# Kernel optimization log

Hardware: AMD Instinct MI355X
Metric: run time of the kernel (lower is better)

The kernel has to match this reference:

```python
"""One inference step (2 layers) of an interleaved hybrid decoder: chunked gMLP spatial-gating mixer / sliding-window GQA with attention sinks, each followed by a gated ConvFFN.

Layer i uses token mixer (i mod 2): even layers = chunked spatial gating unit (chunks of 128), odd layers = sliding-window (128) grouped-query attention with learned per-head sinks, QK-norm and rotary.
Every layer: x += mixer(rmsnorm(x)); x += convffn(rmsnorm(x)).

Inputs:
  x_prompt        (BATCH, SEQ, D_MODEL)          positions 0..SEQ-1
  x_sample        (DEC_BATCH, DEC_SEQ, D_MODEL)  positions PAST_LEN..PAST_LEN+DEC_SEQ-1
  cache_swa_k     (N_B_LAYERS, DEC_BATCH, WINDOW, N_KV_HEADS, HEAD_DIM)  keys (normed + rotary) of positions PAST_LEN-WINDOW..PAST_LEN-1
  cache_swa_v     (N_B_LAYERS, DEC_BATCH, WINDOW, N_KV_HEADS, HEAD_DIM)
  state_ffn_conv  (DEPTH, DEC_BATCH, CONV_W-1, 2*D_FF)  last up-projected rows of each ConvFFN
  then the weights.
Outputs (tuple):
  y_prompt                 (BATCH, SEQ, D_MODEL)
  y_sample                 (DEC_BATCH, DEC_SEQ, D_MODEL)
  state_sgu_v_sample       (N_A_LAYERS, DEC_BATCH, DEC_SEQ, SGU_WIDTH)  normalised v rows of the newly opened chunk
  cache_swa_k_prompt       (N_B_LAYERS, BATCH, WINDOW, N_KV_HEADS, HEAD_DIM)
  cache_swa_v_prompt       (N_B_LAYERS, BATCH, WINDOW, N_KV_HEADS, HEAD_DIM)
  cache_swa_k_sample       (N_B_LAYERS, DEC_BATCH, WINDOW, N_KV_HEADS, HEAD_DIM)  updated window buffer
  cache_swa_v_sample       (N_B_LAYERS, DEC_BATCH, WINDOW, N_KV_HEADS, HEAD_DIM)
  state_ffn_conv_prompt    (DEPTH, BATCH, CONV_W-1, 2*D_FF)
  state_ffn_conv_sample    (DEPTH, DEC_BATCH, CONV_W-1, 2*D_FF)
"""
import jax, jax.numpy as jnp
from jax import lax

D_MODEL = 1024
BATCH = 8
SEQ = 2048
DEPTH = 2
DEC_BATCH = 128
DEC_SEQ = 8
PAST_LEN = 8192

N_MIXERS = 2
N_A_LAYERS = (DEPTH + 1) // 2
N_B_LAYERS = DEPTH // 2
CHUNK = 128
SGU_WIDTH = 2 * D_MODEL
SGU_GROUPS = 8
SGU_GROUP_DIM = SGU_WIDTH // SGU_GROUPS
HEAD_DIM = 64
N_HEADS = D_MODEL // HEAD_DIM
N_KV_HEADS = 4
GQA_GROUP = N_HEADS // N_KV_HEADS
WINDOW = 128
ROPE_THETA = 10000.0
D_FF = 2816
CONV_W = 3
EPS = 1e-6


def rms_norm(x, g):
    xf = x.astype(jnp.float32)
    y = xf * lax.rsqrt(jnp.mean(xf * xf, axis=-1, keepdims=True) + EPS)
    return (y * g.astype(jnp.float32)).astype(x.dtype)


def layer_norm(x, g, b):
    xf = x.astype(jnp.float32)
    mu = jnp.mean(xf, axis=-1, keepdims=True)
    var = jnp.mean(jnp.square(xf - mu), axis=-1, keepdims=True)
    y = (xf - mu) * lax.rsqrt(var + EPS)
    return (y * g.astype(jnp.float32) + b.astype(jnp.float32)).astype(x.dtype)


def rope(x, pos):
    inv_freq = jnp.power(jnp.float32(ROPE_THETA), -jnp.arange(0, HEAD_DIM, 2, dtype=jnp.float32) / HEAD_DIM)
    ang = pos.astype(jnp.float32)[:, None] * inv_freq[None, :]
    cos = jnp.cos(ang)[None, :, None, :]
    sin = jnp.sin(ang)[None, :, None, :]
    xf = x.astype(jnp.float32)
    x1, x2 = jnp.split(xf, 2, axis=-1)
    return jnp.concatenate([x1 * cos - x2 * sin, x2 * cos + x1 * sin], axis=-1).astype(x.dtype)


def sgu_mixer(h, w_in, ln_g, ln_b, w_s, b_s, w_out):
    bsz, length, _ = h.shape
    z = jax.nn.gelu(h @ w_in)
    u, v = jnp.split(z, 2, axis=-1)
    v = layer_norm(v, ln_g, ln_b)
    n_chunks = -(-length // CHUNK)
    pad = n_chunks * CHUNK - length
    vp = jnp.pad(v, ((0, 0), (0, pad), (0, 0))).reshape(bsz, n_chunks, CHUNK, SGU_GROUPS, SGU_GROUP_DIM)
    causal = jnp.tril(jnp.ones((CHUNK, CHUNK), dtype=bool))
    w = jnp.where(causal[None], w_s, 0.0)
    mixed = jnp.einsum('gts,bnsgc->bntgc', w, vp) + b_s.T[:, :, None]
    mixed = mixed.reshape(bsz, n_chunks * CHUNK, SGU_WIDTH)[:, :length]
    return (u * mixed) @ w_out, v


def swa_project(h, w_qkv, q_norm, k_norm, pos):
    bsz, length, _ = h.shape
    qkv = h @ w_qkv
    q, k, v = jnp.split(qkv, [N_HEADS * HEAD_DIM, (N_HEADS + N_KV_HEADS) * HEAD_DIM], axis=-1)
    q = q.reshape(bsz, length, N_HEADS, HEAD_DIM)
    k = k.reshape(bsz, length, N_KV_HEADS, HEAD_DIM)
    v = v.reshape(bsz, length, N_KV_HEADS, HEAD_DIM)
    q = rope(rms_norm(q, q_norm), pos)
    k = rope(rms_norm(k, k_norm), pos)
    return q, k, v


def sink_attention(q, k, v, q_pos, k_pos, sinks):
    scale = HEAD_DIM ** -0.5
    logits = jnp.einsum('bnqkgd,bnskd->bnkgqs', q, k, preferred_element_type=jnp.float32) * scale
    rel = q_pos[:, :, None] - k_pos[:, None, :]
    valid = (rel >= 0) & (rel < WINDOW) & (k_pos[:, None, :] >= 0)
    logits = jnp.where(valid[None, :, None, None], logits, -jnp.inf)
    sink = sinks.astype(jnp.float32).reshape(1, 1, N_KV_HEADS, GQA_GROUP, 1, 1)
    m = jnp.maximum(jnp.max(logits, axis=-1, keepdims=True), sink)
    p = jnp.exp(logits - m)
    denom = jnp.sum(p, axis=-1, keepdims=True) + jnp.exp(sink - m)
    probs = (p / denom).astype(v.dtype)
    return jnp.einsum('bnkgqs,bnskd->bnqkgd', probs, v)


def swa_prompt(h, w_qkv, q_norm, k_norm, sinks, w_o):
    bsz, length, _ = h.shape
    pos = jnp.arange(length, dtype=jnp.int32)
    q, k, v = swa_project(h, w_qkv, q_norm, k_norm, pos)
    nb = length // WINDOW
    qb = q.reshape(bsz, nb, WINDOW, N_KV_HEADS, GQA_GROUP, HEAD_DIM)
    kb = k.reshape(bsz, nb, WINDOW, N_KV_HEADS, HEAD_DIM)
    vb = v.reshape(bsz, nb, WINDOW, N_KV_HEADS, HEAD_DIM)
    shift = ((0, 0), (1, 0), (0, 0), (0, 0), (0, 0))
    k_band = jnp.concatenate([jnp.pad(kb, shift)[:, :-1], kb], axis=2)
    v_band = jnp.concatenate([jnp.pad(vb, shift)[:, :-1], vb], axis=2)
    q_pos = pos.reshape(nb, WINDOW)
    k_pos = jnp.concatenate([q_pos - WINDOW, q_pos], axis=1)
    o = sink_attention(qb, k_band, v_band, q_pos, k_pos, sinks)
    y = o.reshape(bsz, length, N_HEADS * HEAD_DIM) @ w_o
    return y, k[:, -WINDOW:], v[:, -WINDOW:]


def swa_sample(h, buf_k, buf_v, w_qkv, q_norm, k_norm, sinks, w_o):
    bsz, length, _ = h.shape
    buf_len = buf_k.shape[1]
    pos = PAST_LEN + jnp.arange(length, dtype=jnp.int32)
    q, k, v = swa_project(h, w_qkv, q_norm, k_norm, pos)
    k_all = jnp.concatenate([buf_k, k], axis=1)
    v_all = jnp.concatenate([buf_v, v], axis=1)
    k_pos = jnp.concatenate([PAST_LEN - buf_len + jnp.arange(buf_len, dtype=jnp.int32), pos])
    qb = q.reshape(bsz, 1, length, N_KV_HEADS, GQA_GROUP, HEAD_DIM)
    o = sink_attention(qb, k_all[:, None], v_all[:, None], pos[None], k_pos[None], sinks)
    y = o.reshape(bsz, length, N_HEADS * HEAD_DIM) @ w_o
    return y, k_all[:, -WINDOW:], v_all[:, -WINDOW:]


def conv_ffn(h, past, norm_g, w_up, conv_w, conv_b, w_down):
    length = h.shape[1]
    a = rms_norm(h, norm_g) @ w_up
    a_ext = jnp.concatenate([past.astype(a.dtype), a], axis=1)
    c = conv_b + sum(conv_w[j] * a_ext[:, j:j + length] for j in range(CONV_W))
    gate, val = jnp.split(c, 2, axis=-1)
    y = (jax.nn.silu(gate) * val) @ w_down
    return y, a_ext[:, -(CONV_W - 1):]


def setup_inputs(seed: int = 0) -> dict:
    key = jax.random.key(seed)
    ks = jax.random.split(key, 32)
    f32 = jnp.float32
    nrm = lambda k, shape, scale: jax.random.normal(k, shape, f32) * scale
    qkv_out = (N_HEADS + 2 * N_KV_HEADS) * HEAD_DIM
    buf_len = min(WINDOW, PAST_LEN)
    return {
        'x_prompt': nrm(ks[0], (BATCH, SEQ, D_MODEL), 1.0),
        'x_sample': nrm(ks[1], (DEC_BATCH, DEC_SEQ, D_MODEL), 1.0),
        'cache_swa_k': nrm(ks[2], (N_B_LAYERS, DEC_BATCH, buf_len, N_KV_HEADS, HEAD_DIM), 1.0),
        'cache_swa_v': nrm(ks[3], (N_B_LAYERS, DEC_BATCH, buf_len, N_KV_HEADS, HEAD_DIM), 1.0),
        'state_ffn_conv': nrm(ks[4], (DEPTH, DEC_BATCH, CONV_W - 1, 2 * D_FF), 1.0),
        'mix_norm_g': 1.0 + nrm(ks[5], (DEPTH, D_MODEL), 0.02),
        'sgu_w_in': nrm(ks[6], (N_A_LAYERS, D_MODEL, 2 * SGU_WIDTH), D_MODEL ** -0.5),
        'sgu_ln_g': 1.0 + nrm(ks[7], (N_A_LAYERS, SGU_WIDTH), 0.02),
        'sgu_ln_b': nrm(ks[8], (N_A_LAYERS, SGU_WIDTH), 0.02),
        'sgu_w_s': nrm(ks[9], (N_A_LAYERS, SGU_GROUPS, CHUNK, CHUNK), CHUNK ** -0.5),
        'sgu_b_s': 1.0 + nrm(ks[10], (N_A_LAYERS, SGU_GROUPS, CHUNK), 0.1),
        'sgu_w_out': nrm(ks[11], (N_A_LAYERS, SGU_WIDTH, D_MODEL), SGU_WIDTH ** -0.5),
        'attn_w_qkv': nrm(ks[12], (N_B_LAYERS, D_MODEL, qkv_out), D_MODEL ** -0.5),
        'attn_q_norm': 1.0 + nrm(ks[13], (N_B_LAYERS, HEAD_DIM), 0.02),
        'attn_k_norm': 1.0 + nrm(ks[14], (N_B_LAYERS, HEAD_DIM), 0.02),
        'attn_sinks': nrm(ks[15], (N_B_LAYERS, N_HEADS), 1.0),
        'attn_w_o': nrm(ks[16], (N_B_LAYERS, N_HEADS * HEAD_DIM, D_MODEL), (N_HEADS * HEAD_DIM) ** -0.5),
        'ffn_norm_g': 1.0 + nrm(ks[17], (DEPTH, D_MODEL), 0.02),
        'ffn_w_up': nrm(ks[18], (DEPTH, D_MODEL, 2 * D_FF), D_MODEL ** -0.5),
        'ffn_conv_w': nrm(ks[19], (DEPTH, CONV_W, 2 * D_FF), CONV_W ** -0.5),
        'ffn_conv_b': nrm(ks[20], (DEPTH, 2 * D_FF), 0.02),
        'ffn_w_down': nrm(ks[21], (DEPTH, D_FF, D_MODEL), D_FF ** -0.5),
    }


def reference(x_prompt, x_sample, cache_swa_k, cache_swa_v, state_ffn_conv,
              mix_norm_g, sgu_w_in, sgu_ln_g, sgu_ln_b, sgu_w_s, sgu_b_s, sgu_w_out,
              attn_w_qkv, attn_q_norm, attn_k_norm, attn_sinks, attn_w_o,
              ffn_norm_g, ffn_w_up, ffn_conv_w, ffn_conv_b, ffn_w_down):
    yp, ys = x_prompt, x_sample
    sgu_v_s = []
    kp, vp, ksm, vsm = [], [], [], []
    conv_p, conv_s = [], []
    for layer in range(DEPTH):
        j = layer // N_MIXERS
        hp = rms_norm(yp, mix_norm_g[layer])
        hs = rms_norm(ys, mix_norm_g[layer])
        if layer % N_MIXERS == 0:
            sgu_args = (sgu_w_in[j], sgu_ln_g[j], sgu_ln_b[j], sgu_w_s[j], sgu_b_s[j], sgu_w_out[j])
            op, _ = sgu_mixer(hp, *sgu_args)
            os_, v_rows = sgu_mixer(hs, *sgu_args)
            sgu_v_s.append(v_rows)
        else:
            op, k_p, v_p = swa_prompt(hp, attn_w_qkv[j], attn_q_norm[j], attn_k_norm[j], attn_sinks[j], attn_w_o[j])
            os_, k_s, v_s = swa_sample(hs, cache_swa_k[j], cache_swa_v[j], attn_w_qkv[j], attn_q_norm[j],
                                       attn_k_norm[j], attn_sinks[j], attn_w_o[j])
            kp.append(k_p); vp.append(v_p); ksm.append(k_s); vsm.append(v_s)
        yp = yp + op
        ys = ys + os_
        zero_past = jnp.zeros((yp.shape[0], CONV_W - 1, 2 * D_FF), dtype=yp.dtype)
        fp, cp = conv_ffn(yp, zero_past, ffn_norm_g[layer], ffn_w_up[layer], ffn_conv_w[layer], ffn_conv_b[layer], ffn_w_down[layer])
        fs, cs = conv_ffn(ys, state_ffn_conv[layer], ffn_norm_g[layer], ffn_w_up[layer], ffn_conv_w[layer], ffn_conv_b[layer], ffn_w_down[layer])
        yp = yp + fp
        ys = ys + fs
        conv_p.append(cp); conv_s.append(cs)
    return (yp, ys, jnp.stack(sgu_v_s), jnp.stack(kp), jnp.stack(vp), jnp.stack(ksm), jnp.stack(vsm),
            jnp.stack(conv_p), jnp.stack(conv_s))
```

## Files before the change

### kernel.hip

```cpp
#include <hip/hip_runtime.h>
#include <cstdio>
#include <cstdint>

#define REP_P0 1
#define REP_P2 1
#define REP_P8 1
#define REP_P9 1
#define REP_P4 1
#define REP_P4NULL 0
#define REP_P1 1
#define REP_P3 1
#define REP_P7 1
#define PROBE_P3NULL 0
constexpr int DM = 1024, NP = 16384, NS = 1024, T = NP + NS;
constexpr int SEQ = 2048, NBP = 8, NBS = 128, DSEQ = 8, PAST = 8192;
constexpr int SW = 2048, DFF = 2816, UPW = 5632, QKVW = 1536, NH = 16, NKV = 4, HD = 64;
constexpr float EPS = 1e-6f;
constexpr float QSCALE = 0.125f * 1.4426950408889634f;
constexpr float LOG2E = 1.4426950408889634f;

constexpr size_t O_Y = 0, O_SGUV = 17825792, O_CKP = 19922944, O_CVP = 20185088, O_CKS = 20447232, O_CVS = 24641536, O_STP = 28835840, O_STS = 29016064;

constexpr size_t MiB = 1u << 20;
constexpr size_t WS_CTL = 0, CTL_ZERO_BYTES = 1 * MiB;
constexpr size_t WS_HB = 1 * MiB;
constexpr size_t WS_WSB = 7 * MiB;
constexpr size_t WS_ROPE = 7 * MiB + 256 * 1024;
constexpr size_t WS_WIN = 8 * MiB, WS_WOUT = 16 * MiB, WS_WUP0 = 20 * MiB, WS_WUP1 = 31 * MiB, WS_WDN0 = 42 * MiB, WS_WDN1 = 47 * MiB + 512 * 1024;
constexpr size_t WS_WQKV = 53 * MiB, WS_WO = 56 * MiB;
constexpr size_t WS_XB = 58 * MiB;
constexpr size_t WS_BIG = 92 * MiB;
constexpr size_t WS_U = WS_BIG, WS_V = WS_BIG + 68 * MiB;
constexpr size_t WS_G = WS_BIG;
constexpr size_t WS_QKV = WS_BIG, WS_QO = WS_BIG + 51 * MiB, WS_KN = WS_BIG + 85 * MiB, WS_VT = WS_BIG + 94 * MiB;
constexpr size_t WS_END = 256 * MiB;
constexpr int CW_BAR = 4096;
constexpr size_t CTL_LNS = 256 * 1024;
constexpr size_t CTL_RSS = 512 * 1024;

constexpr int RING_BYTES = 131072, XS_OFF = RING_BYTES, XS_BYTES = 8192, XP_OFF = XS_OFF + XS_BYTES, XP_BYTES = 5120, LDSCTL_OFF = XP_OFF + XP_BYTES, MISC_OFF = LDSCTL_OFF + 320, LDS_BYTES = 147456;
static_assert(MISC_OFF + 128 <= LDS_BYTES, "LDS map");

#define GAS __attribute__((address_space(1)))
#define LAS __attribute__((address_space(3)))
typedef unsigned short bf16;
typedef unsigned v4u __attribute__((ext_vector_type(4)));
typedef unsigned v2u __attribute__((ext_vector_type(2)));
typedef float f32x4 __attribute__((ext_vector_type(4)));
typedef float f32x2 __attribute__((ext_vector_type(2)));
typedef float f32x16 __attribute__((ext_vector_type(16)));
typedef short bf16x8 __attribute__((ext_vector_type(8)));
typedef GAS unsigned gu32;

typedef __bf16 bf16x2_hw __attribute__((ext_vector_type(2)));
__device__ __forceinline__ unsigned pk2(float lo, float hi) { const f32x2 v = {lo, hi}; return __builtin_bit_cast(unsigned, __builtin_convertvector(v, bf16x2_hw)); }
__device__ __forceinline__ unsigned f2bf(float f) { return pk2(f, 0.f) & 0xffffu; }
__device__ __forceinline__ float bflo(unsigned w) { return __uint_as_float(w << 16); }
__device__ __forceinline__ float bfhi(unsigned w) { return __uint_as_float(w & 0xffff0000u); }
__device__ __forceinline__ float bf1(bf16 x) { return __uint_as_float((unsigned)x << 16); }
__device__ __forceinline__ unsigned cvt_pk_bf16(float lo, float hi) { unsigned r; asm volatile("v_cvt_pk_bf16_f32 %0, %1, %2" : "=v"(r) : "v"(lo), "v"(hi)); return r; }
__device__ __forceinline__ float gelu_tanh(float x) {
    const float u = x * (0.7978845608f + 0.0356774081f * x * x);
    const float e = __builtin_amdgcn_exp2f(-2.885390082f * u);
    return x * __builtin_amdgcn_rcpf(1.0f + e);
}
__device__ __forceinline__ f32x2 gelu_tanh2(f32x2 x) {
    const f32x2 x2 = x * x; const f32x2 a = x * (x2 * (-0.10294323948f) + (-2.3022081983f));
    f32x2 e; e.x = __builtin_amdgcn_exp2f(a.x); e.y = __builtin_amdgcn_exp2f(a.y);
    const f32x2 d = e + 1.0f; f32x2 r; r.x = __builtin_amdgcn_rcpf(d.x); r.y = __builtin_amdgcn_rcpf(d.y);
    return x * r;
}
__device__ __forceinline__ f32x2 silu_mul2(f32x2 g, f32x2 v) {
    const f32x2 a = g * (-LOG2E); f32x2 e; e.x = __builtin_amdgcn_exp2f(a.x); e.y = __builtin_amdgcn_exp2f(a.y);
    const f32x2 d = e + 1.0f; f32x2 r; r.x = __builtin_amdgcn_rcpf(d.x); r.y = __builtin_amdgcn_rcpf(d.y);
    return (g * r) * v;
}
__device__ __forceinline__ float silu_f(float x) { return x * __builtin_amdgcn_rcpf(1.0f + __builtin_amdgcn_exp2f(-LOG2E * x)); }
__device__ __forceinline__ float dpp_shr1(float oldv, float src) {
    return __builtin_bit_cast(float, __builtin_amdgcn_update_dpp(__builtin_bit_cast(int, oldv), __builtin_bit_cast(int, src), 0x111, 0xf, 0xf, false));
}

__device__ __forceinline__ int tid_fresh() { int t = threadIdx.x; asm volatile("" : "+v"(t)); return t; }
namespace pg8 {
#define PG8_LAS __attribute__((address_space(3)))
typedef unsigned short bf16_t;
typedef unsigned u32x4 __attribute__((ext_vector_type(4)));
constexpr int BM = 256, BK = 64, HALF = 128, HTB = HALF * BK * 2, STAGE_BYTES = 8 * HTB, NXCD = 8, WGM = 8;

__host__ __device__ __forceinline__ int lds_byte(int r, int c) { const int st = (r >> 4) * 2 + (c >> 5), rr = r & 15, cc = c & 31, ob = rr * 64 + cc * 2; return st * 1024 + (ob ^ (((ob >> 9) & 1) << 5)); }
__host__ __device__ __forceinline__ void stage_rc(int b, int& R, int& C) { const int st = b / 1024, sb = b % 1024, swz = sb ^ (((sb >> 9) & 1) << 5); R = (st >> 1) * 16 + swz / 64; C = (st & 1) * 32 + (swz % 64) / 2; }
__host__ __device__ __forceinline__ int perm32(int rho) { const int n = rho >> 4, i = rho & 15; return 8 * (i >> 2) + 4 * n + (i & 3); }

struct Unit { int pm, pn; };
struct Gemm { const bf16_t* A; const bf16_t* Bt; int M, N, K; };

struct StaticOrder {
    int nM, nN, nwg, G, c;
    __host__ __device__ __forceinline__ void init(int M, int N, int G_, int c_) { nM = M / BM; nN = N / BM; nwg = nM * nN; G = G_; c = c_; }
    __host__ __device__ __forceinline__ bool next(int i, Unit& u) const {
        const long L = (long)i * G + c; if (L >= nwg) return false;
        int wgid = (int)L; { const int q = nwg / NXCD, r = nwg % NXCD, xcd = wgid % NXCD, off = wgid / NXCD; wgid = (xcd < r ? xcd * (q + 1) : r * (q + 1) + (xcd - r) * q) + off; }
        const int nig = WGM * nN, gid = wgid / nig, fm = gid * WGM, gsz = (nM - fm) < WGM ? (nM - fm) : WGM;
        u.pm = fm + ((wgid % nig) % gsz); u.pn = (wgid % nig) / gsz; return true;
    }
    __device__ __forceinline__ void a_ready(const Unit&) const {}
    __device__ __forceinline__ void done(const Unit&) const {}
};


struct EpiGelu {
    static constexpr bool FUSEX = false;
    static constexpr bool WCOL = true, PDMA = false, PERM = true, PERMA = false, RIDE = true;
    bf16_t* U; bf16_t* V; float* lnS;
    __device__ __forceinline__ void operator()(f32x4 (&acc)[2][2][4][2], const Unit& u, int wr, int wc, int fr, int fq) const {
        const bool isv = u.pn >= 8; bf16_t* base = isv ? V : U;
        const int colt = (u.pn & 7) * BM + wc * 64 + 8 * fq, row0 = u.pm * BM + wr * 64 + fr;
#pragma unroll
        for (int ai = 0; ai < 2; ++ai)
#pragma unroll
            for (int m = 0; m < 4; ++m) { const int row = row0 + ai * HALF + m * 16; bf16_t* rowp = base + (size_t)row * SW + colt; float s = 0.f, q = 0.f;
#pragma unroll
                for (int bj = 0; bj < 2; ++bj) { f32x4 v0 = acc[ai][bj][m][0], v1 = acc[ai][bj][m][1];
                    { const f32x2 a = gelu_tanh2((f32x2){v0[0], v0[1]}), b = gelu_tanh2((f32x2){v0[2], v0[3]}), c = gelu_tanh2((f32x2){v1[0], v1[1]}), d = gelu_tanh2((f32x2){v1[2], v1[3]});
                      v0 = (f32x4){a.x, a.y, b.x, b.y}; v1 = (f32x4){c.x, c.y, d.x, d.y}; }
                    if (isv) {
#pragma unroll
                        for (int x = 0; x < 4; ++x) { s += v0[x] + v1[x]; q += v0[x] * v0[x] + v1[x] * v1[x]; } }
                    u32x4 w; w.x = cvt_pk_bf16(v0[0], v0[1]); w.y = cvt_pk_bf16(v0[2], v0[3]); w.z = cvt_pk_bf16(v1[0], v1[1]); w.w = cvt_pk_bf16(v1[2], v1[3]);
                    *(u32x4*)(rowp + (bj ^ wr) * 32) = w; }
                if (isv) { s += __shfl_xor(s, 16); s += __shfl_xor(s, 32); q += __shfl_xor(q, 16); q += __shfl_xor(q, 32);
                    if (fq == 0) { atomicAdd(lnS + 2 * row, s); atomicAdd(lnS + 2 * row + 1, q); } } }
    }
    __device__ __forceinline__ void extra(const f32x4 (&ax)[2], const Unit& u, int wr, int wc, int fr, int fq) const {
        const bool isv = u.pn >= 8; bf16_t* base = isv ? V : U; const int row = NP + 16 * u.pm + fr;
        f32x4 v0 = ax[0], v1 = ax[1];
        { const f32x2 a = gelu_tanh2((f32x2){v0[0], v0[1]}), b = gelu_tanh2((f32x2){v0[2], v0[3]}), c = gelu_tanh2((f32x2){v1[0], v1[1]}), d = gelu_tanh2((f32x2){v1[2], v1[3]});
          v0 = (f32x4){a.x, a.y, b.x, b.y}; v1 = (f32x4){c.x, c.y, d.x, d.y}; }
        u32x4 w; w.x = cvt_pk_bf16(v0[0], v0[1]); w.y = cvt_pk_bf16(v0[2], v0[3]); w.z = cvt_pk_bf16(v1[0], v1[1]); w.w = cvt_pk_bf16(v1[2], v1[3]);
        *(u32x4*)(base + (size_t)row * SW + (u.pn & 7) * BM + wc * 64 + wr * 32 + 8 * fq) = w;
        if (isv) { float s = 0.f, q = 0.f;
#pragma unroll
            for (int x = 0; x < 4; ++x) { s += v0[x] + v1[x]; q += v0[x] * v0[x] + v1[x] * v1[x]; }
            s += __shfl_xor(s, 16); s += __shfl_xor(s, 32); q += __shfl_xor(q, 16); q += __shfl_xor(q, 32);
            if (fq == 0) { atomicAdd(lnS + 2 * row, s); atomicAdd(lnS + 2 * row + 1, q); } }
    }
};

template <int MODE> struct EpiResid {
    static constexpr bool WCOL = true, PDMA = false, PERM = true, PERMA = false, RIDE = true;
    const float* base_p; const float* base_s; float* out; bf16_t* XB; float* rss;
    __device__ __forceinline__ void row8(const f32x4& a0, const f32x4& a1, size_t off, bool samp, float& ss) const {
        f32x4 b0, b1;
        if (MODE == 0) { const float* bb = samp ? (base_s - (size_t)NP * DM) : base_p; b0 = *(const f32x4*)(bb + off); b1 = *(const f32x4*)(bb + off + 4); }
        else { const u32x4 r = *(const u32x4*)(XB + off); b0 = (f32x4){bflo(r.x), bfhi(r.x), bflo(r.y), bfhi(r.y)}; b1 = (f32x4){bflo(r.z), bfhi(r.z), bflo(r.w), bfhi(r.w)}; }
        const f32x4 o0 = b0 + a0, o1 = b1 + a1;
        if (MODE == 2) { *(f32x4*)(out + off) = o0; *(f32x4*)(out + off + 4) = o1; }
        else {
#pragma unroll
            for (int x = 0; x < 4; ++x) ss += o0[x] * o0[x] + o1[x] * o1[x];
            u32x4 w; w.x = cvt_pk_bf16(o0[0], o0[1]); w.y = cvt_pk_bf16(o0[2], o0[3]); w.z = cvt_pk_bf16(o1[0], o1[1]); w.w = cvt_pk_bf16(o1[2], o1[3]);
            *(u32x4*)(XB + off) = w; }
    }
    __device__ __forceinline__ void fin8(const f32x4& b0, const f32x4& b1, const f32x4& a0, const f32x4& a1, size_t off, float& ss) const {
        const f32x4 o0 = b0 + a0, o1 = b1 + a1;
        if (MODE == 2) { *(f32x4*)(out + off) = o0; *(f32x4*)(out + off + 4) = o1; }
        else {
#pragma unroll
            for (int x = 0; x < 4; ++x) ss += o0[x] * o0[x] + o1[x] * o1[x];
            u32x4 w; w.x = cvt_pk_bf16(o0[0], o0[1]); w.y = cvt_pk_bf16(o0[2], o0[3]); w.z = cvt_pk_bf16(o1[0], o1[1]); w.w = cvt_pk_bf16(o1[2], o1[3]);
            *(u32x4*)(XB + off) = w; }
    }
    static constexpr bool FUSEX = true;
    __device__ __forceinline__ void fused(f32x4 (&acc)[2][2][4][2], const f32x4 (&ax)[2], const Unit& u, int wr, int wc, int fr, int fq) const {
        const int row0 = u.pm * BM + wr * 64 + fr, col0 = u.pn * BM + wc * 64 + 8 * fq; const bool samp = u.pm >= NP / BM;
        const int rowx = NP + 16 * u.pm + fr; const size_t offx = (size_t)rowx * DM + u.pn * BM + wc * 64 + wr * 32 + 8 * fq;
        f32x4 xb0, xb1; u32x4 xraw;
        if (MODE == 0) { const float* bx_ = base_s - (size_t)NP * DM; xb0 = *(const f32x4*)(bx_ + offx); xb1 = *(const f32x4*)(bx_ + offx + 4); }
        else xraw = *(const u32x4*)(XB + offx);
#define RES_X() do { float ssx = 0.f; if (MODE != 0) { xb0 = (f32x4){bflo(xraw.x), bfhi(xraw.x), bflo(xraw.y), bfhi(xraw.y)}; xb1 = (f32x4){bflo(xraw.z), bfhi(xraw.z), bflo(xraw.w), bfhi(xraw.w)}; } \
            fin8(xb0, xb1, ax[0], ax[1], offx, ssx); if (MODE != 2) { ssx += __shfl_xor(ssx, 16); ssx += __shfl_xor(ssx, 32); if (fq == 0) atomicAdd(rss + rowx, ssx); } } while (0)
        if (MODE == 0) {
            const float* bb = samp ? (base_s - (size_t)NP * DM) : base_p;
            f32x4 rb[2][2][2][2];
#define RES_LD0(q_) do { _Pragma("unroll") for (int mm = 0; mm < 2; ++mm) _Pragma("unroll") for (int bj = 0; bj < 2; ++bj) { \
                const size_t off_ = (size_t)(row0 + ((q_) >> 1) * HALF + (((q_) & 1) * 2 + mm) * 16) * DM + col0 + (bj ^ wr) * 32; rb[(q_) & 1][mm][bj][0] = *(const f32x4*)(bb + off_); rb[(q_) & 1][mm][bj][1] = *(const f32x4*)(bb + off_ + 4); } } while (0)
            RES_LD0(0);
            RES_X();
#pragma unroll
            for (int q = 0; q < 4; ++q) { if (q + 1 < 4) RES_LD0(q + 1);
#pragma unroll
                for (int mm = 0; mm < 2; ++mm) { const int ai = q >> 1, m = (q & 1) * 2 + mm, row = row0 + ai * HALF + m * 16; const size_t off = (size_t)row * DM + col0; float ss = 0.f;
#pragma unroll
                    for (int bj = 0; bj < 2; ++bj) fin8(rb[q & 1][mm][bj][0], rb[q & 1][mm][bj][1], acc[ai][bj][m][0], acc[ai][bj][m][1], off + (bj ^ wr) * 32, ss);
                    ss += __shfl_xor(ss, 16); ss += __shfl_xor(ss, 32); if (fq == 0) atomicAdd(rss + row, ss); } }
#undef RES_LD0
        } else {
            u32x4 rb[2][4][2];
#define RES_LD1(ai_, m_) do { _Pragma("unroll") for (int bj = 0; bj < 2; ++bj) rb[ai_][m_][bj] = *(const u32x4*)(XB + (size_t)(row0 + (ai_) * HALF + (m_) * 16) * DM + col0 + (bj ^ wr) * 32); } while (0)
#pragma unroll
            for (int q = 0; q < 6; ++q) RES_LD1(q >> 2, q & 3);
            RES_X();
#pragma unroll
            for (int ai = 0; ai < 2; ++ai)
#pragma unroll
                for (int m = 0; m < 4; ++m) { const int row = row0 + ai * HALF + m * 16; const size_t off = (size_t)row * DM + col0; float ss = 0.f;
                    if (ai == 0 && m == 1) RES_LD1(1, 2);
                    if (ai == 0 && m == 2) RES_LD1(1, 3);
#pragma unroll
                    for (int bj = 0; bj < 2; ++bj) { const u32x4 r = rb[ai][m][bj];
                        fin8((f32x4){bflo(r.x), bfhi(r.x), bflo(r.y), bfhi(r.y)}, (f32x4){bflo(r.z), bfhi(r.z), bflo(r.w), bfhi(r.w)}, acc[ai][bj][m][0], acc[ai][bj][m][1], off + (bj ^ wr) * 32, ss); }
                if (MODE != 2) { ss += __shfl_xor(ss, 16); ss += __shfl_xor(ss, 32); if (fq == 0) atomicAdd(rss + row, ss); } }
        }
#undef RES_X
#undef RES_LD1
    }
    __device__ __forceinline__ void extra(const f32x4 (&ax)[2], const Unit& u, int wr, int wc, int fr, int fq) const {
        const int row = NP + 16 * u.pm + fr; const size_t off = (size_t)row * DM + u.pn * BM + wc * 64 + wr * 32 + 8 * fq; float ss = 0.f;
        row8(ax[0], ax[1], off, true, ss);
        if (MODE != 2) { ss += __shfl_xor(ss, 16); ss += __shfl_xor(ss, 32); if (fq == 0) atomicAdd(rss + row, ss); }
    }
};

struct EpiQKV {
    static constexpr bool WCOL = false, PDMA = false, PERM = true, PERMA = true, RIDE = false;
    bf16_t* QO; bf16_t* Kn; bf16_t* Vt; bf16_t* Vs; const float* rss; const float* qn; const float* kn; const f32x2* rope; float* out;
    __device__ __forceinline__ void operator()(f32x4 (&acc)[2][2][4][2], const Unit& u, int wr, int wc, int fr, int fq) const {
        const bool samp = u.pm >= NP / BM;
        if (u.pn < 5) {
            const bool isk = u.pn == 4; const float* gn = isk ? kn : qn; const float osc = isk ? 1.0f : QSCALE;
            const f32x4 gl0 = *(const f32x4*)(gn + 8 * fq), gl1 = *(const f32x4*)(gn + 8 * fq + 4), gh0 = *(const f32x4*)(gn + 32 + 8 * fq), gh1 = *(const f32x4*)(gn + 32 + 8 * fq + 4);
            const f32x4* sp = (const f32x4*)(rope + 32 + 8 * fq); const f32x4 st0 = sp[0], st1 = sp[1], st2 = sp[2], st3 = sp[3];
            f32x4 tb[2][4], r4s[2];
#define QKV_TLOAD(ai_) do { const int row0_ = u.pm * BM + (ai_) * HALF + wr * 64 + 4 * fr; r4s[ai_] = *(const f32x4*)(rss + row0_); \
                const int pi0_ = samp ? SEQ + (row0_ & 7) : (row0_ & (SEQ - 1)); const f32x4* tp_ = (const f32x4*)(rope + pi0_ * 32 + 8 * fq); \
                tb[ai_][0] = tp_[0]; tb[ai_][1] = tp_[1]; tb[ai_][2] = tp_[2]; tb[ai_][3] = tp_[3]; } while (0)
            QKV_TLOAD(0);
#pragma unroll
            for (int ai = 0; ai < 2; ++ai) { const int row0 = u.pm * BM + ai * HALF + wr * 64 + 4 * fr; const f32x4 r4 = r4s[ai];
                f32x4 t0 = tb[ai][0], t1 = tb[ai][1], t2 = tb[ai][2], t3 = tb[ai][3];
#pragma unroll
                for (int m = 0; m < 4; ++m) { const int row = row0 + m; const float rs = __builtin_amdgcn_rsqf(r4[m] * (1.0f / DM) + EPS);
                    if (ai == 0 && m == 1) QKV_TLOAD(1);
                    if (m > 0) {
#define ROT_STEP(t_, s_) do { const f32x4 o_ = t_; t_[0] = o_[0] * s_[0] - o_[1] * s_[1]; t_[1] = o_[1] * s_[0] + o_[0] * s_[1]; t_[2] = o_[2] * s_[2] - o_[3] * s_[3]; t_[3] = o_[3] * s_[2] + o_[2] * s_[3]; } while (0)
                        ROT_STEP(t0, st0); ROT_STEP(t1, st1); ROT_STEP(t2, st2); ROT_STEP(t3, st3);
#undef ROT_STEP
                    }
                    f32x4 l0 = acc[ai][0][m][0] * rs, l1 = acc[ai][0][m][1] * rs, h0 = acc[ai][1][m][0] * rs, h1 = acc[ai][1][m][1] * rs;
                    float ss = 0.f;
#pragma unroll
                    for (int x = 0; x < 4; ++x) ss += l0[x] * l0[x] + l1[x] * l1[x] + h0[x] * h0[x] + h1[x] * h1[x];
                    ss += __shfl_xor(ss, 16); ss += __shfl_xor(ss, 32);
                    const float hr = __builtin_amdgcn_rsqf(ss * (1.0f / HD) + EPS);
                    l0 = l0 * hr * gl0; l1 = l1 * hr * gl1; h0 = h0 * hr * gh0; h1 = h1 * hr * gh1;
                    f32x4 ol0, ol1, oh0, oh1;
                    ol0[0] = l0[0] * t0[0] - h0[0] * t0[1]; oh0[0] = h0[0] * t0[0] + l0[0] * t0[1]; ol0[1] = l0[1] * t0[2] - h0[1] * t0[3]; oh0[1] = h0[1] * t0[2] + l0[1] * t0[3];
                    ol0[2] = l0[2] * t1[0] - h0[2] * t1[1]; oh0[2] = h0[2] * t1[0] + l0[2] * t1[1]; ol0[3] = l0[3] * t1[2] - h0[3] * t1[3]; oh0[3] = h0[3] * t1[2] + l0[3] * t1[3];
                    ol1[0] = l1[0] * t2[0] - h1[0] * t2[1]; oh1[0] = h1[0] * t2[0] + l1[0] * t2[1]; ol1[1] = l1[1] * t2[2] - h1[1] * t2[3]; oh1[1] = h1[1] * t2[2] + l1[1] * t2[3];
                    ol1[2] = l1[2] * t3[0] - h1[2] * t3[1]; oh1[2] = h1[2] * t3[0] + l1[2] * t3[1]; ol1[3] = l1[3] * t3[2] - h1[3] * t3[3]; oh1[3] = h1[3] * t3[2] + l1[3] * t3[3];
                    u32x4 wl, wh;
                    wl.x = cvt_pk_bf16(ol0[0] * osc, ol0[1] * osc); wl.y = cvt_pk_bf16(ol0[2] * osc, ol0[3] * osc); wl.z = cvt_pk_bf16(ol1[0] * osc, ol1[1] * osc); wl.w = cvt_pk_bf16(ol1[2] * osc, ol1[3] * osc);
                    wh.x = cvt_pk_bf16(oh0[0] * osc, oh0[1] * osc); wh.y = cvt_pk_bf16(oh0[2] * osc, oh0[3] * osc); wh.z = cvt_pk_bf16(oh1[0] * osc, oh1[1] * osc); wh.w = cvt_pk_bf16(oh1[2] * osc, oh1[3] * osc);
                    { bf16_t* d = isk ? Kn + (size_t)row * 256 + wc * HD + 8 * fq : QO + (size_t)row * DM + (4 * u.pn + wc) * HD + 8 * fq; *(u32x4*)d = wl; *(u32x4*)(d + 32) = wh; }
                    if (isk) {
                        float* co = nullptr;
                        if (samp) co = out + O_CKS + (((size_t)((row - NP) >> 3) * 128 + 120 + (row & 7)) * NKV + wc) * HD + 8 * fq;
                        else if ((row & (SEQ - 1)) >= SEQ - 128) co = out + O_CKP + (((size_t)(row >> 11) * 128 + ((row & (SEQ - 1)) - (SEQ - 128))) * NKV + wc) * HD + 8 * fq;
                        if (co) { *(f32x4*)co = ol0; *(f32x4*)(co + 4) = ol1; *(f32x4*)(co + 32) = oh0; *(f32x4*)(co + 36) = oh1; } }
                } }
        } else {
            f32x4 r4v[2];
#pragma unroll
            for (int ai = 0; ai < 2; ++ai) r4v[ai] = *(const f32x4*)(rss + u.pm * BM + ai * HALF + wr * 64 + 4 * fr);
#pragma unroll
            for (int ai = 0; ai < 2; ++ai) { const int row0 = u.pm * BM + ai * HALF + wr * 64 + 4 * fr; const f32x4 r4 = r4v[ai];
                f32x4 rs4;
#pragma unroll
                for (int m = 0; m < 4; ++m) rs4[m] = __builtin_amdgcn_rsqf(r4[m] * (1.0f / DM) + EPS);
#pragma unroll
                for (int bj = 0; bj < 2; ++bj) { const int kvh = 2 * bj + (wc >> 1), d0 = 32 * (wc & 1) + 8 * fq;
                    if (!samp) { bf16_t* vp = Vt + ((size_t)((u.pm >> 3) * NKV + kvh) * HD + d0) * SEQ + (row0 & (SEQ - 1));
#pragma unroll
                        for (int n = 0; n < 2; ++n)
#pragma unroll
                            for (int x = 0; x < 4; ++x) { v2u w; w.x = cvt_pk_bf16(acc[ai][bj][0][n][x] * rs4[0], acc[ai][bj][1][n][x] * rs4[1]); w.y = cvt_pk_bf16(acc[ai][bj][2][n][x] * rs4[2], acc[ai][bj][3][n][x] * rs4[3]);
                                *(v2u*)(vp + (size_t)(4 * n + x) * SEQ) = w; }
                        if ((u.pm & 7) == 7 && ai == 1) {
#pragma unroll
                            for (int m = 0; m < 4; ++m) { float* co = out + O_CVP + (((size_t)(u.pm >> 3) * 128 + ((row0 + m) & 127)) * NKV + kvh) * HD + d0;
                                *(f32x4*)co = acc[ai][bj][m][0] * rs4[m]; *(f32x4*)(co + 4) = acc[ai][bj][m][1] * rs4[m]; } }
                    } else {
#pragma unroll
                        for (int m = 0; m < 4; ++m) { const int row = row0 + m; const f32x4 v0 = acc[ai][bj][m][0] * rs4[m], v1 = acc[ai][bj][m][1] * rs4[m];
                            u32x4 w; w.x = cvt_pk_bf16(v0[0], v0[1]); w.y = cvt_pk_bf16(v0[2], v0[3]); w.z = cvt_pk_bf16(v1[0], v1[1]); w.w = cvt_pk_bf16(v1[2], v1[3]);
                            *(u32x4*)(Vs + (size_t)(row - NP) * 256 + kvh * HD + d0) = w;
                            float* co = out + O_CVS + (((size_t)((row - NP) >> 3) * 128 + 120 + (row & 7)) * NKV + kvh) * HD + d0; *(f32x4*)co = v0; *(f32x4*)(co + 4) = v1; } } } }
        }
    }
};

struct EpiNull {
    static constexpr bool WCOL = false, PDMA = false, PERM = true, PERMA = true, RIDE = false;
    float* D;
    __device__ __forceinline__ void operator()(f32x4 (&acc)[2][2][4][2], const Unit& u, int wr, int wc, int fr, int fq) const {
        f32x4 s = (f32x4){0.f, 0.f, 0.f, 0.f};
#pragma unroll
        for (int ai = 0; ai < 2; ++ai)
#pragma unroll
            for (int bj = 0; bj < 2; ++bj)
#pragma unroll
                for (int m = 0; m < 4; ++m) { s += acc[ai][bj][m][0]; s += acc[ai][bj][m][1]; }
        D[((size_t)(u.pm * 32 + u.pn) * 8 + wr * 4 + wc) * 64 + fq * 16 + fr] = s[0] + s[1] + s[2] + s[3];
    }
};

template <bool RIDE_> struct EpiNull2 {
    static constexpr bool WCOL = false, PDMA = false, PERM = true, PERMA = false, RIDE = RIDE_;
    float* D;
    __device__ __forceinline__ void operator()(f32x4 (&acc)[2][2][4][2], const Unit& u, int wr, int wc, int fr, int fq) const {
        f32x4 s = (f32x4){0.f, 0.f, 0.f, 0.f};
#pragma unroll
        for (int ai = 0; ai < 2; ++ai)
#pragma unroll
            for (int bj = 0; bj < 2; ++bj)
#pragma unroll
                for (int m = 0; m < 4; ++m) { s += acc[ai][bj][m][0]; s += acc[ai][bj][m][1]; }
        D[((size_t)(u.pm * 32 + u.pn) * 8 + wr * 4 + wc) * 64 + fq * 16 + fr] = s[0] + s[1] + s[2] + s[3];
    }
    __device__ __forceinline__ void extra(const f32x4 (&ax)[2], const Unit& u, int wr, int wc, int fr, int fq) const {
        const f32x4 s = ax[0] + ax[1];
        D[1048576 + ((size_t)(u.pm * 32 + u.pn) * 8 + wr * 4 + wc) * 64 + fq * 16 + fr] = s[0] + s[1] + s[2] + s[3];
    }
};
struct EpiUpConv {
    static constexpr bool WCOL = false, PDMA = true, PERM = true, PERMA = true, RIDE = false;
    bf16_t* G; const float* rss; const float* cw; const float* cb; const float* past; float* HB; float* st_p; float* st_s; PG8_LAS float* xs;
    __device__ __forceinline__ void pdma(PG8_LAS unsigned char* xp, const Unit& u, int wid, int lane) const {
        if (wid < 4) { const float* src = (wid < 3 ? cw + (size_t)wid * UPW : cb) + (lane >> 5) * DFF + u.pn * HALF + (lane & 31) * 4;
            __builtin_amdgcn_global_load_lds((const unsigned*)src, (PG8_LAS unsigned*)(xp + wid * 1024), 16, 0, 0); }
        else if (wid == 4) { __builtin_amdgcn_global_load_lds((const unsigned*)(rss + u.pm * BM + lane * 4), (PG8_LAS unsigned*)(xp + 4096), 16, 0, 0); }
    }
    PG8_LAS unsigned char* xp;
    __device__ __forceinline__ void operator()(f32x4 (&acc)[2][2][4][2], const Unit& u, int wr, int wc, int fr, int fq) const {
        const bool samp = u.pm >= NP / BM;
        const int f0 = u.pn * HALF + wc * 32 + 8 * fq;
        f32x4 r4s[2];
#pragma unroll
        for (int ai = 0; ai < 2; ++ai) r4s[ai] = *(const PG8_LAS f32x4*)(xp + 4096 + (ai * HALF + wr * 64 + 4 * fr) * 4);
#pragma unroll
        for (int ai = 0; ai < 2; ++ai) { const f32x4 r4 = r4s[ai];
#pragma unroll
            for (int m = 0; m < 4; ++m) { const float rs = __builtin_amdgcn_rsqf(r4[m] * (1.0f / DM) + EPS);
#pragma unroll
                for (int bj = 0; bj < 2; ++bj) { acc[ai][bj][m][0] = acc[ai][bj][m][0] * rs; acc[ai][bj][m][1] = acc[ai][bj][m][1] * rs; } } }
        if (fr == 15) {
#pragma unroll
            for (int ai = 0; ai < 2; ++ai) { const int s = 2 * ai + wr;
#pragma unroll
                for (int bj = 0; bj < 2; ++bj)
#pragma unroll
                    for (int mm = 0; mm < 2; ++mm)
#pragma unroll
                        for (int n = 0; n < 2; ++n) *(PG8_LAS f32x4*)(xs + 4 * ((((((s * 4 + wc) * 4 + fq) * 2 + bj) * 2 + mm) * 2) + n)) = acc[ai][bj][2 + mm][n]; } }
        if (!samp) {
            if (wr == 0 && fr == 0) {
#pragma unroll
                for (int bj = 0; bj < 2; ++bj)
#pragma unroll
                    for (int mm = 0; mm < 2; ++mm)
#pragma unroll
                        for (int n = 0; n < 2; ++n) *(f32x4*)(HB + ((size_t)u.pm * 4 + mm) * UPW + bj * DFF + f0 + 4 * n) = acc[0][bj][mm][n]; }
            if (wr == 1 && fr == 15) {
#pragma unroll
                for (int bj = 0; bj < 2; ++bj)
#pragma unroll
                    for (int mm = 0; mm < 2; ++mm)
#pragma unroll
                        for (int n = 0; n < 2; ++n) { const f32x4 v = acc[1][bj][2 + mm][n]; *(f32x4*)(HB + ((size_t)u.pm * 4 + 2 + mm) * UPW + bj * DFF + f0 + 4 * n) = v;
                            if ((u.pm & 7) == 7) *(f32x4*)(st_p + ((size_t)(u.pm >> 3) * 2 + mm) * UPW + bj * DFF + f0 + 4 * n) = v; } }
        } else if (fr & 1) {
#pragma unroll
            for (int ai = 0; ai < 2; ++ai) { const int b = 32 * (u.pm - NP / BM) + 8 * (2 * ai + wr) + (fr >> 1);
#pragma unroll
                for (int bj = 0; bj < 2; ++bj)
#pragma unroll
                    for (int mm = 0; mm < 2; ++mm)
#pragma unroll
                        for (int n = 0; n < 2; ++n) *(f32x4*)(st_s + ((size_t)b * 2 + mm) * UPW + bj * DFF + f0 + 4 * n) = acc[ai][bj][2 + mm][n]; } }
        asm volatile("s_waitcnt lgkmcnt(0)" ::: "memory"); __builtin_amdgcn_s_barrier(); asm volatile("" ::: "memory");
        v2u olo[2][4];
#pragma unroll
        for (int n = 0; n < 2; ++n) {
            f32x4 w0[2], w1[2], w2[2], bb[2];
#pragma unroll
            for (int bj = 0; bj < 2; ++bj) { const int o = bj * 512 + (wc * 32 + 8 * fq + 4 * n) * 4; w0[bj] = *(const PG8_LAS f32x4*)(xp + o); w1[bj] = *(const PG8_LAS f32x4*)(xp + 1024 + o); w2[bj] = *(const PG8_LAS f32x4*)(xp + 2048 + o); bb[bj] = *(const PG8_LAS f32x4*)(xp + 3072 + o); }
#pragma unroll
            for (int ai = 0; ai < 2; ++ai) { const int s = 2 * ai + wr;
                f32x4 cc[2][4];
#pragma unroll
                for (int bj = 0; bj < 2; ++bj) {
                    f32x4 B2, B3;
                    if (s == 0) { B2 = (f32x4){0.f, 0.f, 0.f, 0.f}; B3 = B2; }
                    else { const int sp = s - 1; B2 = *(PG8_LAS f32x4*)(xs + 4 * ((((((sp * 4 + wc) * 4 + fq) * 2 + bj) * 2 + 0) * 2) + n)); B3 = *(PG8_LAS f32x4*)(xs + 4 * ((((((sp * 4 + wc) * 4 + fq) * 2 + bj) * 2 + 1) * 2) + n)); }
                    const f32x4 v0 = acc[ai][bj][0][n], v1 = acc[ai][bj][1][n], v2 = acc[ai][bj][2][n], v3 = acc[ai][bj][3][n];
                    f32x4 P2, P3;
#pragma unroll
                    for (int x = 0; x < 4; ++x) { P2[x] = dpp_shr1(B2[x], v2[x]); P3[x] = dpp_shr1(B3[x], v3[x]); }
                    cc[bj][0] = bb[bj] + w2[bj] * v0 + w1[bj] * P3 + w0[bj] * P2;
                    cc[bj][1] = bb[bj] + w2[bj] * v1 + w1[bj] * v0 + w0[bj] * P3;
                    if (samp) { const int b = 32 * (u.pm - NP / BM) + 8 * s + (fr >> 1);
                        const f32x4 S2 = *(const f32x4*)(past + ((size_t)b * 2 + 0) * UPW + bj * DFF + f0 + 4 * n), S3 = *(const f32x4*)(past + ((size_t)b * 2 + 1) * UPW + bj * DFF + f0 + 4 * n);
                        if (!(fr & 1)) { cc[bj][0] = bb[bj] + w2[bj] * v0 + w1[bj] * S3 + w0[bj] * S2; cc[bj][1] = bb[bj] + w2[bj] * v1 + w1[bj] * v0 + w0[bj] * S3; } }
                    cc[bj][2] = bb[bj] + w2[bj] * v2 + w1[bj] * v1 + w0[bj] * v0;
                    cc[bj][3] = bb[bj] + w2[bj] * v3 + w1[bj] * v2 + w0[bj] * v1; }
#pragma unroll
                for (int m = 0; m < 4; ++m) { const int row = u.pm * BM + ai * HALF + wr * 64 + 4 * fr + m;
                    const f32x2 oa = silu_mul2((f32x2){cc[0][m][0], cc[0][m][1]}, (f32x2){cc[1][m][0], cc[1][m][1]}), ob = silu_mul2((f32x2){cc[0][m][2], cc[0][m][3]}, (f32x2){cc[1][m][2], cc[1][m][3]});
                    if (n == 0) { olo[ai][m].x = cvt_pk_bf16(oa.x, oa.y); olo[ai][m].y = cvt_pk_bf16(ob.x, ob.y); }
                    else { u32x4 w; w.x = olo[ai][m].x; w.y = olo[ai][m].y; w.z = cvt_pk_bf16(oa.x, oa.y); w.w = cvt_pk_bf16(ob.x, ob.y); *(u32x4*)(G + (size_t)row * DFF + f0) = w; } } } }
    }
};

template <class Epi, class Sched, bool ALIGN_EPI = true>
__device__ __forceinline__ void gemm_phase(PG8_LAS unsigned char* lds, const Gemm g, const Sched& S, const Epi& E) {
    const int tid = tid_fresh(), wid = __builtin_amdgcn_readfirstlane(tid >> 6), lane = tid & 63, wr = wid >> 2, wc = wid & 3, fr = lane & 15, fq = lane >> 4;
    const int K = g.K, nt = K / BK;
    unsigned voffA[2], voffB[2];
#pragma unroll
    for (int i = 0; i < 2; ++i) { int R, C; stage_rc(tid * 16 + i * 8192, R, C); const int Rb = Epi::WCOL ? (64 * (R >> 5) + perm32(R & 31)) : (Epi::PERM ? ((R & ~31) + perm32(R & 31)) : R);
        const int Ra = Epi::PERMA ? ((R & 64) + 4 * (R & 15) + ((R >> 4) & 3)) : R;
        voffA[i] = (unsigned)(Ra * K + C) * 2u; voffB[i] = (unsigned)(Rb * K + C) * 2u; }
    const size_t kstep = (size_t)(BK * 2);
    const size_t hstep = (size_t)HALF * K * 2;
    const size_t tstep = 2 * hstep;
    const size_t bhstep = Epi::WCOL ? (size_t)32 * K * 2 : hstep;
    const unsigned ldsw = (unsigned)wid * 1024u;
    const int aoff = lds_byte(wr * 64 + fr, fq * 8), boff = lds_byte(wc * 32 + fr, fq * 8);
    const int bsw = Epi::RIDE ? wr : 0;
#define PG8_SA(b, h) (((b) * 2 + (h)) * HTB)
#define PG8_SB(b, h) ((4 + (b) * 2 + (h)) * HTB)
    const __amdgpu_buffer_rsrc_t rsA = __builtin_amdgcn_make_buffer_rsrc((void*)g.A, 0, 0x7ffffff0, 0x00020000), rsB = __builtin_amdgcn_make_buffer_rsrc((void*)g.Bt, 0, 0x7ffffff0, 0x00020000);
#define PG8_STAGE(bufoff, gbase, voff) do { const bool isA_ = ((const void*)(voff) == (const void*)voffA); \
        const unsigned so_ = (unsigned)((const char*)(gbase) - (isA_ ? (const char*)g.A : (const char*)g.Bt)); \
        _Pragma("unroll") for (int _i = 0; _i < 2; ++_i) { \
            if (isA_) __builtin_amdgcn_raw_ptr_buffer_load_lds(rsA, (PG8_LAS void*)(lds + (bufoff) + ldsw + _i * 8192), 16, (voff)[_i], so_, 0, 0); \
            else      __builtin_amdgcn_raw_ptr_buffer_load_lds(rsB, (PG8_LAS void*)(lds + (bufoff) + ldsw + _i * 8192), 16, (voff)[_i], so_, 0, 0); } } while (0)
#define PG8_LDA(dst, b, h) do { _Pragma("unroll") for (int m = 0; m < 4; ++m) _Pragma("unroll") for (int k = 0; k < 2; ++k) dst[m][k] = *(const PG8_LAS bf16x8*)(lds + PG8_SA(b, h) + aoff + m * 2048 + k * 1024); } while (0)
#define PG8_LDB(dst, b, h) do { _Pragma("unroll") for (int n = 0; n < 2; ++n) _Pragma("unroll") for (int k = 0; k < 2; ++k) dst[n][k] = *(const PG8_LAS bf16x8*)(lds + PG8_SB(b, 0) + ((h) ^ bsw) * HTB + boff + n * 2048 + k * 1024); } while (0)
#define PG8_MMA(ai, bj, At, Bt) do { __builtin_amdgcn_s_setprio(1); _Pragma("unroll") for (int m = 0; m < 4; ++m) _Pragma("unroll") for (int n = 0; n < 2; ++n) _Pragma("unroll") for (int k = 0; k < 2; ++k) \
        acc[ai][bj][m][n] = __builtin_amdgcn_mfma_f32_16x16x32_bf16(Bt[n][k], At[m][k], acc[ai][bj][m][n], 0, 0, 0); __builtin_amdgcn_s_setprio(0); } while (0)
#define PG8_WAIT_V(n) asm volatile("s_waitcnt vmcnt(" #n ")" ::: "memory")
#define PG8_WAIT_L(n) asm volatile("s_waitcnt lgkmcnt(" #n ")" ::: "memory")
#define PG8_BAR __builtin_amdgcn_s_barrier()
#define PG8_SCHED __builtin_amdgcn_sched_barrier(0)
    Unit cur, nxt; int ui = 0;
    if (!S.next(0, cur)) return;
    f32x4 acc[2][2][4][2];
#pragma unroll
    for (int a = 0; a < 2; ++a)
#pragma unroll
        for (int b = 0; b < 2; ++b)
#pragma unroll
            for (int m = 0; m < 4; ++m)
#pragma unroll
                for (int n = 0; n < 2; ++n) acc[a][b][m][n] = (f32x4){0.f, 0.f, 0.f, 0.f};
    bf16x8 At[4][2], B0[2][2], B1[2][2];
    const char* cA = (const char*)g.A + (size_t)cur.pm * tstep; const char* cB = (const char*)g.Bt + (size_t)cur.pn * tstep;
    f32x4 accx[2]; bf16x8 axf[2]; const unsigned xlane = (unsigned)(fr * K + 8 * fq) * 2u; unsigned xrow = 0;
#define PG8_XDMA(tile, xr) do { if (wid < 2) { const char* gp_ = (const char*)g.A + (size_t)(xr) + (size_t)(tile) * 128 + xlane + wid * 64; \
        __builtin_amdgcn_global_load_lds((const unsigned*)gp_, (PG8_LAS unsigned*)(lds + XS_OFF + ((tile) & 3) * 2048 + wid * 1024), 16, 0, 0); } } while (0)
    if constexpr (Epi::RIDE) { accx[0] = (f32x4){0.f, 0.f, 0.f, 0.f}; accx[1] = accx[0];
        xrow = (unsigned)(NP + 16 * cur.pm) * (unsigned)K * 2u; PG8_XDMA(0, xrow); PG8_XDMA(1, xrow); }
#define PG8_XMMA(Bs) do { _Pragma("unroll") for (int n = 0; n < 2; ++n) _Pragma("unroll") for (int k = 0; k < 2; ++k) accx[n] = __builtin_amdgcn_mfma_f32_16x16x32_bf16(Bs[n][k], axf[k], accx[n], 0, 0, 0); } while (0)
#define PG8_RIDE_LD(tt) do { if constexpr (Epi::RIDE) { \
        axf[0] = *(const PG8_LAS bf16x8*)(lds + XS_OFF + ((tt) & 3) * 2048 + lane * 16); axf[1] = *(const PG8_LAS bf16x8*)(lds + XS_OFF + ((tt) & 3) * 2048 + 1024 + lane * 16); } } while (0)
#define PG8_RIDE(tt) do { if constexpr (Epi::RIDE) { PG8_XMMA(B0); \
        const bool in_ = (tt) + 2 < nt; const unsigned xr_ = in_ ? xrow : (has_next ? (unsigned)(NP + 16 * nxt.pm) * (unsigned)K * 2u : xrow); const int ti_ = in_ ? (tt) + 2 : (tt) + 2 - nt; \
        PG8_XDMA(ti_, xr_); } } while (0)
    S.a_ready(cur);
    PG8_STAGE(PG8_SB(0, 0), cB, voffB); PG8_STAGE(PG8_SB(0, 1), cB + bhstep, voffB); PG8_STAGE(PG8_SA(0, 0), cA, voffA); PG8_STAGE(PG8_SA(0, 1), cA + hstep, voffA);
    if (wr == 1) PG8_BAR;
    PG8_WAIT_V(2); PG8_BAR;
    PG8_STAGE(PG8_SB(1, 0), cB + kstep, voffB); PG8_STAGE(PG8_SA(1, 0), cA + kstep, voffA); PG8_STAGE(PG8_SB(1, 1), cB + bhstep + kstep, voffB);
    PG8_WAIT_V(6); PG8_BAR;
    for (;;) {
        const bool has_next = S.next(ui + 1, nxt);
        const char* nA = has_next ? (const char*)g.A + (size_t)nxt.pm * tstep : cA; const char* nB = has_next ? (const char*)g.Bt + (size_t)nxt.pn * tstep : cB;
        for (int t = 0; t < nt; t += 2) {
            const bool last = (t == nt - 2);
            const char* a1 = cA + (size_t)(t + 1) * kstep;
            const char* a2 = last ? nA : cA + (size_t)(t + 2) * kstep; const char* b2 = last ? nB : cB + (size_t)(t + 2) * kstep;
            const char* a3 = a2 + kstep; const char* b3 = b2 + kstep;
            if (last && has_next) S.a_ready(nxt);
            if constexpr (Epi::PDMA) { if (last) E.pdma(lds + XP_OFF, cur, wid, lane); }
            PG8_LDB(B0, 0, 0); PG8_LDB(B1, 0, 1); PG8_SCHED; PG8_LDA(At, 0, 0); PG8_STAGE(PG8_SA(1, 1), a1 + hstep, voffA);
            PG8_WAIT_V(8); PG8_WAIT_L(0); PG8_BAR; PG8_MMA(0, 0, At, B0); PG8_MMA(0, 1, At, B1); PG8_BAR; PG8_SCHED;
            PG8_LDA(At, 0, 1); PG8_RIDE_LD(t); PG8_STAGE(PG8_SB(0, 0), b2, voffB); PG8_STAGE(PG8_SB(0, 1), b2 + bhstep, voffB); PG8_STAGE(PG8_SA(0, 0), a2, voffA);
            PG8_WAIT_V(8); PG8_WAIT_L(0); PG8_BAR; PG8_MMA(1, 0, At, B0); PG8_MMA(1, 1, At, B1); PG8_RIDE(t); PG8_BAR; PG8_SCHED;
            PG8_LDB(B0, 1, 0); PG8_LDB(B1, 1, 1); PG8_SCHED; PG8_LDA(At, 1, 0); PG8_STAGE(PG8_SA(0, 1), a2 + hstep, voffA);
            PG8_WAIT_V(8); PG8_WAIT_L(0); PG8_BAR; PG8_MMA(0, 0, At, B0); PG8_MMA(0, 1, At, B1); PG8_BAR; PG8_SCHED;
            PG8_LDA(At, 1, 1); PG8_RIDE_LD(t + 1); PG8_STAGE(PG8_SB(1, 0), b3, voffB); PG8_STAGE(PG8_SB(1, 1), b3 + bhstep, voffB); PG8_STAGE(PG8_SA(1, 0), a3, voffA);
            PG8_WAIT_V(8); PG8_WAIT_L(0); PG8_BAR; PG8_MMA(1, 0, At, B0); PG8_MMA(1, 1, At, B1); PG8_RIDE(t + 1); PG8_BAR; PG8_SCHED;
        }
        if constexpr (ALIGN_EPI) { if (wr == 0) PG8_BAR; }
        int fr_e = fr, fq_e = fq; asm volatile("" : "+v"(fr_e), "+v"(fq_e));
        if constexpr (Epi::RIDE) {
            if constexpr (Epi::FUSEX) E.fused(acc, accx, cur, wr, wc, fr_e, fq_e);
            else { E.extra(accx, cur, wr, wc, fr_e, fq_e); E(acc, cur, wr, wc, fr_e, fq_e); }
            accx[0] = (f32x4){0.f, 0.f, 0.f, 0.f}; accx[1] = accx[0]; if (has_next) xrow = (unsigned)(NP + 16 * nxt.pm) * (unsigned)K * 2u; }
        else E(acc, cur, wr, wc, fr_e, fq_e);
        S.done(cur);
        if (!has_next) break;
#pragma unroll
        for (int a = 0; a < 2; ++a)
#pragma unroll
            for (int b = 0; b < 2; ++b)
#pragma unroll
                for (int m = 0; m < 4; ++m)
#pragma unroll
                    for (int n = 0; n < 2; ++n) acc[a][b][m][n] = (f32x4){0.f, 0.f, 0.f, 0.f};
        cur = nxt; cA = nA; cB = nB; ++ui;
        if constexpr (ALIGN_EPI) { if (wr == 1) PG8_BAR; }
    }
    PG8_WAIT_V(0);
    if constexpr (!ALIGN_EPI) { if (wr == 0) PG8_BAR; }
    PG8_BAR;
#undef PG8_XMMA
#undef PG8_RIDE
#undef PG8_RIDE_LD
#undef PG8_XDMA
#undef PG8_SA
#undef PG8_SB
#undef PG8_STAGE
#undef PG8_LDA
#undef PG8_LDB
#undef PG8_MMA
#undef PG8_WAIT_V
#undef PG8_WAIT_L
#undef PG8_BAR
#undef PG8_SCHED
}
}

#define RLX_AGENT __ATOMIC_RELAXED, __HIP_MEMORY_SCOPE_AGENT
#define XB_TMO      128
#define XB_MISM     192
#define XB_XCNT(j)  (256  + 64 * (j))
#define XB_XSUB(j)  (1280 + 64 * (j))
#define XB_XGEN(j)  (2304 + 64 * (j))
#define XB_TOP      3328
#define XB_TOPGEN   3392
#define XCD_BAR_WORDS 3456
#define XB_SPIN_CAP (1u << 22)
__device__ __forceinline__ unsigned xb_ld(unsigned* p)              { return __hip_atomic_load(p, __ATOMIC_RELAXED, __HIP_MEMORY_SCOPE_AGENT); }
__device__ __forceinline__ unsigned xb_add(unsigned* p, unsigned v) { return __hip_atomic_fetch_add(p, v, __ATOMIC_RELAXED, __HIP_MEMORY_SCOPE_AGENT); }
__device__ __forceinline__ unsigned xb_xcc_id() { return (unsigned)__builtin_amdgcn_s_getreg((3 << 11) | 20) & 0xFu; }
#define XB_SPIN(cond, bar) do { unsigned _sp = 0; while (cond) { __builtin_amdgcn_s_sleep(1); \
    if ((++_sp & 255u) == 0u) { if (xb_ld(&(bar)[XB_TMO])) break; if (_sp > XB_SPIN_CAP) { atomicAdd(&(bar)[XB_TMO], 1u); break; } } } } while (0)
struct XcdBarrier { unsigned* bar; unsigned x; volatile LAS unsigned* st; };
__device__ __forceinline__ XcdBarrier xcd_barrier_post(unsigned* bar, volatile LAS unsigned* st) {
    XcdBarrier b; b.bar = bar; b.x = xb_xcc_id(); b.st = st;
    if (threadIdx.x == 0) { (void)xb_add(&bar[XB_XCNT(b.x)], 1u);
        if (b.x != (blockIdx.x & 7u) || gridDim.x != 256u) (void)xb_add(&bar[XB_MISM], 1u); }
    return b;
}
__device__ __forceinline__ void xcd_barrier_complete(unsigned* bar, unsigned x, unsigned& nloc, unsigned& nx) {
    const unsigned G = gridDim.x * gridDim.y * gridDim.z;
    unsigned sum, cnt, mine, sp = 0u;
    for (;;) {
        sum = 0u; cnt = 0u; mine = 0u;
#pragma unroll
        for (unsigned j = 0; j < 16; ++j) { const unsigned c = xb_ld(&bar[XB_XCNT(j)]); sum += c; cnt += (c > 0u) ? 1u : 0u; mine = (j == x) ? c : mine; }
        if (sum == G) break;
        __builtin_amdgcn_s_sleep(1);
        if ((++sp & 255u) == 0u) { if (xb_ld(&bar[XB_TMO])) break; if (sp > XB_SPIN_CAP) { atomicAdd(&bar[XB_TMO], 1u); break; } }
    }
    nloc = mine > 0u ? mine : 1u; nx = cnt > 0u ? cnt : 1u;
}
__device__ __forceinline__ void xcd_barrier(const XcdBarrier& b, bool local = false) {
    asm volatile("s_waitcnt vmcnt(0)" ::: "memory");
    __syncthreads();
    if (threadIdx.x == 0) {
        unsigned* bar = b.bar;
        __builtin_amdgcn_s_waitcnt(0);
        unsigned nloc = b.st[0], nx = b.st[1];
        if (nloc == 0u) { xcd_barrier_complete(bar, b.x, nloc, nx); b.st[0] = nloc; b.st[1] = nx; }
        const bool lt = local && b.st[2] != 0u;
        const unsigned old = xb_add(&bar[XB_XSUB(b.x)], 1u);
        const unsigned gen = old / nloc;
        if (old + 1u == (gen + 1u) * nloc) {
            if (!lt) {
                __builtin_amdgcn_fence(__ATOMIC_RELEASE, "agent");
                asm volatile("s_waitcnt vmcnt(0)" ::: "memory");
                const unsigned og = xb_add(&bar[XB_TOP], 1u);
                const unsigned tg = og / nx;
                asm volatile("buffer_inv sc1" ::: "memory");
                if (og + 1u == (tg + 1u) * nx) xb_add(&bar[XB_TOPGEN], 1u);
                else XB_SPIN(xb_ld(&bar[XB_TOPGEN]) == tg, bar);
                asm volatile("s_waitcnt vmcnt(0)" ::: "memory");
            } else asm volatile("buffer_inv sc0" ::: "memory");
            xb_add(&bar[XB_XGEN(b.x)], 1u);
            asm volatile("s_waitcnt vmcnt(0)" ::: "memory");
        } else {
            asm volatile("buffer_inv sc0" ::: "memory");
            XB_SPIN(xb_ld(&bar[XB_XGEN(b.x)]) == gen, bar);
            asm volatile("s_waitcnt vmcnt(0)" ::: "memory");
        }
    }
    __syncthreads();
}

struct Args { const float* in[22]; float* out; unsigned char* ws; };
typedef const __attribute__((address_space(4))) char* kptr_t;
__device__ __forceinline__ const void* karg(int byte_off) { kptr_t kp = (kptr_t)__builtin_amdgcn_kernarg_segment_ptr(); return *(const void* const volatile __attribute__((address_space(4)))*)(kp + byte_off); }
#define KIN(k) ((const float*)karg(8 * (k)))
#define KOUT ((float*)karg(176))
#define KWS ((unsigned char*)karg(184))
struct Frame {
    LAS unsigned char* lds; int tid, lane, wave, vcu, G;
};
__device__ __forceinline__ float wave_sum(float v) {
#pragma unroll
    for (int o = 1; o < 64; o <<= 1) v += __shfl_xor(v, o);
    return v;
}

__device__ __forceinline__ int up_row(int n) { const int f = n < DFF ? n : n - DFF; return (f >> 7) * 256 + (n < DFF ? 0 : 128) + (f & 127); }
__device__ __forceinline__ int qkv_row(int n0) { if (n0 >= 1280) return n0; const int h = n0 >> 6, half = (n0 >> 5) & 1; return (h >> 2) * 256 + half * 128 + (h & 3) * 32; }
struct TMat { const float* W; int K, N; bf16* WT; const float* gk; int rowmap; };
struct TItem { f32x4 v[8]; float gv[8]; };
__device__ __forceinline__ void titem_load(TItem& t, const TMat& m, int item, int lane) {
    const int nblk = m.N / 32, kb = item / nblk, nb = item % nblk, k0 = 64 * kb, n0 = 32 * nb;
    const int lk = lane >> 3, ln = 4 * (lane & 7);
#pragma unroll
    for (int i = 0; i < 8; ++i) t.v[i] = *(const f32x4*)(m.W + (size_t)(k0 + 8 * i + lk) * m.N + n0 + ln);
    const float* gp = m.gk ? m.gk : m.W;
#pragma unroll
    for (int i = 0; i < 8; ++i) t.gv[i] = gp[k0 + 8 * i + lk];
}
__device__ __forceinline__ void titem_finish(const TItem& t, const TMat& m, LAS float* scr, int item, int lane) {
    const int nblk = m.N / 32, kb = item / nblk, nb = item % nblk, k0 = 64 * kb, n0 = 32 * nb;
    const int lk = lane >> 3, ln = 4 * (lane & 7);
#pragma unroll
    for (int i = 0; i < 8; ++i) { const int kk = 8 * i + lk; f32x4 x = t.v[i]; x = x * (m.gk ? t.gv[i] : 1.0f);
        LAS float* d = scr + kk * 33 + ln; d[0] = x[0]; d[1] = x[1]; d[2] = x[2]; d[3] = x[3]; }
    asm volatile("s_waitcnt lgkmcnt(0)" ::: "memory");
    const int c = lane & 7; const int r0 = m.rowmap == 1 ? up_row(n0) : (m.rowmap == 2 ? qkv_row(n0) : n0);
#pragma unroll
    for (int j = 0; j < 4; ++j) { const int n = (lane >> 3) + 8 * j; const LAS float* s = scr + (8 * c) * 33 + n;
        v4u o; o.x = pk2(s[0 * 33], s[1 * 33]); o.y = pk2(s[2 * 33], s[3 * 33]); o.z = pk2(s[4 * 33], s[5 * 33]); o.w = pk2(s[6 * 33], s[7 * 33]);
        *(GAS v4u*)(m.WT + (size_t)(r0 + n) * m.K + k0 + 8 * c) = o; }
    asm volatile("s_waitcnt lgkmcnt(0)" ::: "memory");
}
__device__ const double INVF[32] = {
    1.0, 0.7498942093324559, 0.5623413251903491, 0.4216965034285822, 0.31622776601683794, 0.23713737056616552, 0.1778279410038923, 0.1333521432163324,
    0.1, 0.07498942093324558, 0.05623413251903491, 0.042169650342858224, 0.03162277660168379, 0.023713737056616554, 0.01778279410038923, 0.01333521432163324,
    0.01, 0.007498942093324558, 0.005623413251903491, 0.004216965034285823, 0.0031622776601683794, 0.0023713737056616554, 0.0017782794100389228, 0.001333521432163324,
    0.001, 0.0007498942093324559, 0.0005623413251903491, 0.00042169650342858224, 0.00031622776601683794, 0.00023713737056616554, 0.00017782794100389227, 0.0001333521432163324};


__device__ __forceinline__ int cg_total(int group) {
    constexpr int I_IN = 16 * 128, I_OUT = 32 * 32, I_UP = 16 * 176, I_DN = 44 * 32, I_QKV = 16 * 48, I_O = 16 * 32;
    return group == 0 ? I_UP + I_IN + I_OUT : (group == 1 ? I_DN + I_QKV : I_UP + I_DN + I_O);
}
__device__ __forceinline__ int cg_mat(int group, int it, TMat& m) {
    unsigned char* ws = KWS;
    constexpr int I_IN = 16 * 128, I_UP = 16 * 176, I_DN = 44 * 32;
    int r = it;
    if (group == 0) {
        if (r < I_UP) { m = TMat{KIN(18), DM, UPW, (bf16*)(ws + WS_WUP0), KIN(17), 1}; return r; } r -= I_UP;
        if (r < I_IN) { m = TMat{KIN(6), DM, 4096, (bf16*)(ws + WS_WIN), nullptr, 0}; return r; } r -= I_IN;
        m = TMat{KIN(11), SW, DM, (bf16*)(ws + WS_WOUT), nullptr, 0}; return r;
    } else if (group == 1) {
        if (r < I_DN) { m = TMat{KIN(21), DFF, DM, (bf16*)(ws + WS_WDN0), nullptr, 0}; return r; } r -= I_DN;
        m = TMat{KIN(12), DM, QKVW, (bf16*)(ws + WS_WQKV), KIN(5) + DM, 2}; return r;
    } else {
        if (r < I_UP) { m = TMat{KIN(18) + (size_t)DM * UPW, DM, UPW, (bf16*)(ws + WS_WUP1), KIN(17) + DM, 1}; return r; } r -= I_UP;
        if (r < I_DN) { m = TMat{KIN(21) + (size_t)DFF * DM, DFF, DM, (bf16*)(ws + WS_WDN1), nullptr, 0}; return r; } r -= I_DN;
        m = TMat{KIN(16), DM, DM, (bf16*)(ws + WS_WO), nullptr, 0}; return r;
    }
}
template <bool PAIR>
__device__ __forceinline__ void convert_group(int group, int w0, int nw, LAS unsigned char* lds, int wave, int lane) {
    LAS float* scr = (LAS float*)(lds + wave * 16384);
    const int total = cg_total(group);
    if (PAIR) {
        for (int it = w0; it < total; it += 2 * nw) {
            const bool hb = it + nw < total; const int itb = hb ? it + nw : it;
            TMat ma, mb; const int ra = cg_mat(group, it, ma), rb = cg_mat(group, itb, mb);
            TItem ta, tb; titem_load(ta, ma, ra, lane); titem_load(tb, mb, rb, lane);
            titem_finish(ta, ma, scr, ra, lane);
            if (hb) titem_finish(tb, mb, scr, rb, lane);
        }
    } else {
        for (int it = w0; it < total; it += nw) { TMat ma; const int ra = cg_mat(group, it, ma); TItem ta; titem_load(ta, ma, ra, lane); titem_finish(ta, ma, scr, ra, lane); }
    }
}


__device__ __forceinline__ void copy_old_cache(int i0, int i1, int t0, int nthr) {
    float* out = KOUT; const float* cache_k = KIN(2); const float* cache_v = KIN(3);
    for (int i = i0 + t0; i < i1; i += 4 * nthr) {
        f32x4 kk[4], vv[4]; size_t oo[4];
#pragma unroll
        for (int j = 0; j < 4; ++j) { int ii = i + j * nthr; if (ii >= i1) ii = i; const int c4 = ii & 63, r = ii >> 6, w = r % 120, b = r / 120; oo[j] = ((size_t)b * 128 + w) * 256 + c4 * 4;
            kk[j] = *(const f32x4*)(cache_k + oo[j] + 8 * 256); vv[j] = *(const f32x4*)(cache_v + oo[j] + 8 * 256); }
#pragma unroll
        for (int j = 0; j < 4; ++j) { *(f32x4*)(out + O_CKS + oo[j]) = kk[j]; *(f32x4*)(out + O_CVS + oo[j]) = vv[j]; } }
}
constexpr int COPY_ITEMS = NBS * 120 * 64, COPY_SPLIT = (COPY_ITEMS / 10) * 6;

__device__ __forceinline__ int crow(int r, int hi) { return (r & 3) + 8 * (r >> 2) + 4 * hi; }
__device__ __forceinline__ bf16x8 packp(const f32x16& p, int s) {
    v4u w; w.x = cvt_pk_bf16(p[8 * s + 0], p[8 * s + 1]); w.y = cvt_pk_bf16(p[8 * s + 2], p[8 * s + 3]); w.z = cvt_pk_bf16(p[8 * s + 4], p[8 * s + 5]); w.w = cvt_pk_bf16(p[8 * s + 6], p[8 * s + 7]);
    return __builtin_bit_cast(bf16x8, w);
}
__device__ __forceinline__ void softmax5(f32x16 (&p)[5], float sink_l2) {
    float m = sink_l2;
#pragma unroll
    for (int kt = 0; kt < 5; ++kt)
#pragma unroll
        for (int r = 0; r < 16; ++r) m = fmaxf(m, p[kt][r]);
    m = fmaxf(m, __shfl_xor(m, 32));
    float sum = 0.f;
#pragma unroll
    for (int kt = 0; kt < 5; ++kt)
#pragma unroll
        for (int r = 0; r < 16; ++r) { const float e = __builtin_amdgcn_exp2f(p[kt][r] - m); p[kt][r] = e; sum += e; }
    sum += __shfl_xor(sum, 32);
    const float rden = 1.0f / (sum + __builtin_amdgcn_exp2f(sink_l2 - m));
#pragma unroll
    for (int kt = 0; kt < 5; ++kt)
#pragma unroll
        for (int r = 0; r < 16; ++r) p[kt][r] *= rden;
}

constexpr int A_KST = 144, A_VST = 520, A_KOFF = 0, A_VOFF = 256 * A_KST, A_OOFF = A_VOFF + 64 * A_VST;
__device__ __forceinline__ void attn_unit_load(v4u (&kr)[4], v4u (&vr)[4], const bf16* Kn, const bf16* Vt, int b, int kvh, int qblk, int tid) {
#pragma unroll
    for (int i = 0; i < 4; ++i) { const int c = tid + 512 * i;
        { const int key = c >> 3, ch = c & 7; int pos = 128 * (qblk - 1) + key; if (pos < 0) pos = 0; kr[i] = *(const v4u*)(Kn + ((size_t)b * SEQ + pos) * 256 + kvh * HD + ch * 8); }
        { const int d = c >> 5, kc = c & 31; int pos = 128 * (qblk - 1) + 8 * kc; if (pos < 0) pos = 0; vr[i] = *(const v4u*)(Vt + ((size_t)(b * NKV + kvh) * HD + d) * SEQ + pos); } }
}
__device__ __forceinline__ void attn_unit_store(LAS unsigned char* lds, const v4u (&kr)[4], const v4u (&vr)[4], int tid) {
#pragma unroll
    for (int i = 0; i < 4; ++i) { const int c = tid + 512 * i;
        *(LAS v4u*)(lds + A_KOFF + (c >> 3) * A_KST + (c & 7) * 16) = kr[i];
        LAS v2u* vp = (LAS v2u*)(lds + A_VOFF + (c >> 5) * A_VST + (c & 31) * 16); vp[0] = (v2u){vr[i].x, vr[i].y}; vp[1] = (v2u){vr[i].z, vr[i].w}; }
}
__device__ __forceinline__ void attn_q_load(bf16x8 (&qf)[4], const bf16* Q, int b, int h, int qblk, int q0s, int lane) {
    const int r32 = lane & 31, hi = lane >> 5;
    const size_t qrow = (size_t)b * SEQ + 128 * qblk + q0s + r32;
#pragma unroll
    for (int d0 = 0; d0 < 4; ++d0) qf[d0] = *(const bf16x8*)(Q + qrow * DM + h * HD + 16 * d0 + 8 * hi);
}
__device__ __forceinline__ void attn_sub_lds(LAS unsigned char* lds, const bf16x8 (&qf)[4], bf16* O, float sink_l2, int b, int h, int qblk, int q0s, int wave, int lane) {
    const int r32 = lane & 31, hi = lane >> 5;
    f32x16 p[5];
#pragma unroll
    for (int kt = 0; kt < 5; ++kt) {
        const LAS unsigned char* kp = lds + A_KOFF + (q0s + 32 * kt + r32) * A_KST + 16 * hi;
        p[kt] = (f32x16){0.f, 0.f, 0.f, 0.f, 0.f, 0.f, 0.f, 0.f, 0.f, 0.f, 0.f, 0.f, 0.f, 0.f, 0.f, 0.f};
#pragma unroll
        for (int d0 = 0; d0 < 4; ++d0) { const bf16x8 kf = *(const LAS bf16x8*)(kp + 32 * d0); p[kt] = __builtin_amdgcn_mfma_f32_32x32x16_bf16(kf, qf[d0], p[kt], 0, 0, 0); }
    }
    { const int a = r32 - 4 * hi;
#pragma unroll
        for (int r = 0; r < 16; ++r) { const int c0 = (r & 3) + 8 * (r >> 2); if (!(c0 > a)) p[0][r] = -INFINITY; if (!(c0 <= a)) p[4][r] = -INFINITY; }
        if (qblk == 0) {
#pragma unroll
            for (int kt = 0; kt < 4; ++kt) if (q0s + 32 * kt < 128) {
#pragma unroll
                for (int r = 0; r < 16; ++r) p[kt][r] = -INFINITY; } } }
    softmax5(p, sink_l2);
    f32x16 o[2];
#pragma unroll
    for (int d0 = 0; d0 < 2; ++d0) {
        o[d0] = (f32x16){0.f, 0.f, 0.f, 0.f, 0.f, 0.f, 0.f, 0.f, 0.f, 0.f, 0.f, 0.f, 0.f, 0.f, 0.f, 0.f};
        const LAS unsigned char* vp = lds + A_VOFF + (32 * d0 + r32) * A_VST + (q0s + 4 * hi) * 2;
#pragma unroll
        for (int kt = 0; kt < 5; ++kt)
#pragma unroll
            for (int s = 0; s < 2; ++s) { const v2u lo = *(const LAS v2u*)(vp + (32 * kt + 16 * s) * 2), hh = *(const LAS v2u*)(vp + (32 * kt + 16 * s + 8) * 2);
                v4u w; w.x = lo.x; w.y = lo.y; w.z = hh.x; w.w = hh.y;
                o[d0] = __builtin_amdgcn_mfma_f32_32x32x16_bf16(packp(p[kt], s), __builtin_bit_cast(bf16x8, w), o[d0], 0, 0, 0); }
    }
    LAS bf16* stg = (LAS bf16*)(lds + A_OOFF + wave * 4096);
#pragma unroll
    for (int d0 = 0; d0 < 2; ++d0)
#pragma unroll
        for (int r = 0; r < 16; ++r) stg[crow(r, hi) * 64 + 32 * d0 + r32] = (bf16)f2bf(o[d0][r]);
    asm volatile("s_waitcnt lgkmcnt(0)" ::: "memory");
#pragma unroll
    for (int i = 0; i < 4; ++i) { const int row = 8 * i + (lane >> 3), ch = lane & 7; const v4u v = *(const LAS v4u*)(stg + row * 64 + ch * 8);
        *(v4u*)(O + ((size_t)b * SEQ + 128 * qblk + q0s + row) * DM + h * HD + ch * 8) = v; }
    asm volatile("s_waitcnt lgkmcnt(0)" ::: "memory");
}

__device__ __forceinline__ void attn_sample_unit(const bf16* Qn, const bf16* Kn, const bf16* QKV, const float* ck, const float* cv, bf16* O, const float* sinks, int b, int kvh, int lane) {
    const int r32 = lane & 31, hi = lane >> 5, hh = r32 >> 3, qi = r32 & 7, h = 4 * kvh + hh;
    const size_t trow = (size_t)NP + 8 * b + qi;
    bf16x8 qf[4];
#pragma unroll
    for (int d0 = 0; d0 < 4; ++d0) qf[d0] = *(const bf16x8*)(Qn + trow * DM + h * HD + 16 * d0 + 8 * hi);
    f32x16 p[5];
#pragma unroll
    for (int kt = 0; kt < 4; ++kt) {
        const float* kr = ck + (((size_t)b * 128 + 32 * kt + r32) * NKV + kvh) * HD + 8 * hi;
        p[kt] = (f32x16){0.f, 0.f, 0.f, 0.f, 0.f, 0.f, 0.f, 0.f, 0.f, 0.f, 0.f, 0.f, 0.f, 0.f, 0.f, 0.f};
#pragma unroll
        for (int d0 = 0; d0 < 4; ++d0) { const f32x4 a = *(const f32x4*)(kr + 16 * d0), c = *(const f32x4*)(kr + 16 * d0 + 4);
            v4u w; w.x = pk2(a[0], a[1]); w.y = pk2(a[2], a[3]); w.z = pk2(c[0], c[1]); w.w = pk2(c[2], c[3]);
            p[kt] = __builtin_amdgcn_mfma_f32_32x32x16_bf16(__builtin_bit_cast(bf16x8, w), qf[d0], p[kt], 0, 0, 0); }
    }
    {
        const bf16* kr = Kn + ((size_t)NP + 8 * b + (r32 & 7)) * 256 + kvh * HD + 8 * hi;
        p[4] = (f32x16){0.f, 0.f, 0.f, 0.f, 0.f, 0.f, 0.f, 0.f, 0.f, 0.f, 0.f, 0.f, 0.f, 0.f, 0.f, 0.f};
#pragma unroll
        for (int d0 = 0; d0 < 4; ++d0) { v4u w = *(const v4u*)(kr + 16 * d0); if (r32 >= 8) w = (v4u){0u, 0u, 0u, 0u};
            p[4] = __builtin_amdgcn_mfma_f32_32x32x16_bf16(__builtin_bit_cast(bf16x8, w), qf[d0], p[4], 0, 0, 0); }
    }
    { const int a = qi - 4 * hi;
#pragma unroll
        for (int r = 0; r < 4; ++r) { if (!(r > a)) p[0][r] = -INFINITY; if (!(r <= a)) p[4][r] = -INFINITY; }
#pragma unroll
        for (int r = 4; r < 16; ++r) p[4][r] = -INFINITY; }
    softmax5(p, sinks[h] * LOG2E);
    f32x16 o[2];
#pragma unroll
    for (int d0 = 0; d0 < 2; ++d0) {
        o[d0] = (f32x16){0.f, 0.f, 0.f, 0.f, 0.f, 0.f, 0.f, 0.f, 0.f, 0.f, 0.f, 0.f, 0.f, 0.f, 0.f, 0.f};
#pragma unroll
        for (int kt = 0; kt < 4; ++kt)
#pragma unroll
            for (int s = 0; s < 2; ++s) {
                const float* vr = cv + (((size_t)b * 128 + 32 * kt + 16 * s + 4 * hi) * NKV + kvh) * HD + 32 * d0 + r32;
                float e[8];
#pragma unroll
                for (int j = 0; j < 8; ++j) e[j] = vr[(size_t)(8 * (j >> 2) + (j & 3)) * NKV * HD];
                v4u w; w.x = pk2(e[0], e[1]); w.y = pk2(e[2], e[3]); w.z = pk2(e[4], e[5]); w.w = pk2(e[6], e[7]);
                o[d0] = __builtin_amdgcn_mfma_f32_32x32x16_bf16(packp(p[kt], s), __builtin_bit_cast(bf16x8, w), o[d0], 0, 0, 0); }
        {
            const bf16* vr = QKV + ((size_t)8 * b + 4 * hi) * 256 + kvh * HD + 32 * d0 + r32;
            v4u w; w.x = (unsigned)vr[0] | ((unsigned)vr[256] << 16); w.y = (unsigned)vr[512] | ((unsigned)vr[768] << 16); w.z = 0u; w.w = 0u;
            o[d0] = __builtin_amdgcn_mfma_f32_32x32x16_bf16(packp(p[4], 0), __builtin_bit_cast(bf16x8, w), o[d0], 0, 0, 0); }
    }
#pragma unroll
    for (int d0 = 0; d0 < 2; ++d0)
#pragma unroll
        for (int r = 0; r < 16; ++r) { const int cr = crow(r, hi); O[((size_t)NP + 8 * b + (cr & 7)) * DM + (4 * kvh + (cr >> 3)) * HD + 32 * d0 + r32] = (bf16)f2bf(o[d0][r]); }
}


constexpr int AS_KST = 144, AS_VST = 328, AS_UNIT = 160 * AS_KST + 64 * AS_VST, AS_OOFF = 2 * AS_UNIT;
__device__ __forceinline__ void attn_sample_stage(LAS unsigned char* lds, const bf16* Kn, const bf16* Vs, const float* ck, const float* cv, int b, int kvh, int tid) {
#pragma unroll
    for (int i = 0; i < 4; ++i) { const int c = tid + 512 * i, key = c >> 4, d4 = c & 15;
        const f32x4 kx = *(const f32x4*)(ck + (((size_t)b * 128 + key) * NKV + kvh) * HD + 4 * d4), vx = *(const f32x4*)(cv + (((size_t)b * 128 + key) * NKV + kvh) * HD + 4 * d4);
        *(LAS v2u*)(lds + key * AS_KST + d4 * 8) = (v2u){pk2(kx[0], kx[1]), pk2(kx[2], kx[3])};
        LAS bf16* vp = (LAS bf16*)(lds + 160 * AS_KST + (4 * d4) * AS_VST) + key; const unsigned w0 = pk2(vx[0], vx[1]), w1 = pk2(vx[2], vx[3]);
        vp[0] = (bf16)(w0 & 0xffffu); vp[AS_VST / 2] = (bf16)(w0 >> 16); vp[2 * (AS_VST / 2)] = (bf16)(w1 & 0xffffu); vp[3 * (AS_VST / 2)] = (bf16)(w1 >> 16); }
    if (tid < 64) { const int j = tid >> 3, ch = tid & 7; *(LAS v4u*)(lds + (128 + j) * AS_KST + ch * 16) = *(const v4u*)(Kn + ((size_t)NP + 8 * b + j) * 256 + kvh * HD + ch * 8); }
    else if (tid < 64 + 216) { const int z = tid - 64; *(LAS v4u*)(lds + 136 * AS_KST + z * 16) = (v4u){0u, 0u, 0u, 0u}; }
    { const int j = tid >> 6, d = tid & 63; ((LAS bf16*)(lds + 160 * AS_KST + d * AS_VST))[128 + j] = Vs[((size_t)8 * b + j) * 256 + kvh * HD + d]; }
    if (tid < 384) { const int d = tid / 6, q = tid % 6; *(LAS v2u*)(lds + 160 * AS_KST + d * AS_VST + (136 + 4 * q) * 2) = (v2u){0u, 0u}; }
}
__device__ __forceinline__ void attn_sample_stage2(LAS unsigned char* lds, const bf16* Kn, const bf16* Vs, const float* ck, const float* cv, int b, int kvh0, int tid) {
    f32x4 kx[2][4], vx[2][4]; v4u nk[2]; bf16 nv[2];
#pragma unroll
    for (int uu = 0; uu < 2; ++uu) { const int kvh = kvh0 + uu;
#pragma unroll
        for (int i = 0; i < 4; ++i) { const int c = tid + 512 * i, key = c >> 4, d4 = c & 15;
            kx[uu][i] = *(const f32x4*)(ck + (((size_t)b * 128 + key) * NKV + kvh) * HD + 4 * d4); vx[uu][i] = *(const f32x4*)(cv + (((size_t)b * 128 + key) * NKV + kvh) * HD + 4 * d4); }
        { const int t6 = tid & 63, j = t6 >> 3, ch = t6 & 7; nk[uu] = *(const v4u*)(Kn + ((size_t)NP + 8 * b + j) * 256 + kvh * HD + ch * 8); }
        { const int j = tid >> 6, d = tid & 63; nv[uu] = Vs[((size_t)8 * b + j) * 256 + kvh * HD + d]; } }
#pragma unroll
    for (int uu = 0; uu < 2; ++uu) { LAS unsigned char* L = lds + uu * AS_UNIT;
#pragma unroll
        for (int i = 0; i < 4; ++i) { const int c = tid + 512 * i, key = c >> 4, d4 = c & 15; const f32x4 k4 = kx[uu][i], v4 = vx[uu][i];
            *(LAS v2u*)(L + key * AS_KST + d4 * 8) = (v2u){pk2(k4[0], k4[1]), pk2(k4[2], k4[3])};
            LAS bf16* vp = (LAS bf16*)(L + 160 * AS_KST + (4 * d4) * AS_VST) + key; const unsigned w0 = pk2(v4[0], v4[1]), w1 = pk2(v4[2], v4[3]);
            vp[0] = (bf16)(w0 & 0xffffu); vp[AS_VST / 2] = (bf16)(w0 >> 16); vp[2 * (AS_VST / 2)] = (bf16)(w1 & 0xffffu); vp[3 * (AS_VST / 2)] = (bf16)(w1 >> 16); }
        if (tid < 64) { const int j = tid >> 3, ch = tid & 7; *(LAS v4u*)(L + (128 + j) * AS_KST + ch * 16) = nk[uu]; }
        else if (tid < 64 + 216) { const int z = tid - 64; *(LAS v4u*)(L + 136 * AS_KST + z * 16) = (v4u){0u, 0u, 0u, 0u}; }
        { const int j = tid >> 6, d = tid & 63; ((LAS bf16*)(L + 160 * AS_KST + d * AS_VST))[128 + j] = nv[uu]; }
        if (tid < 384) { const int d = tid / 6, q = tid % 6; *(LAS v2u*)(L + 160 * AS_KST + d * AS_VST + (136 + 4 * q) * 2) = (v2u){0u, 0u}; } }
}
__device__ __forceinline__ void attn_sample_q(bf16x8 (&qf)[4], float& sl2, const bf16* Q, const float* sinks, int b, int kvh, int lane) {
    const int r32 = lane & 31, hi = lane >> 5, hh = r32 >> 3, qi = r32 & 7, h = 4 * kvh + hh;
    const size_t trow = (size_t)NP + 8 * b + qi;
#pragma unroll
    for (int d0 = 0; d0 < 4; ++d0) qf[d0] = *(const bf16x8*)(Q + trow * DM + h * HD + 16 * d0 + 8 * hi);
    sl2 = sinks[h] * LOG2E;
}
__device__ __forceinline__ void attn_sample_lds(LAS unsigned char* lds, LAS unsigned char* ostage, const bf16x8 (&qf)[4], float sl2, bf16* O, int b, int kvh, int lane) {
    const int r32 = lane & 31, hi = lane >> 5, qi = r32 & 7;
    f32x16 p[5];
#pragma unroll
    for (int kt = 0; kt < 5; ++kt) { const LAS unsigned char* kp = lds + (32 * kt + r32) * AS_KST + 16 * hi;
        p[kt] = (f32x16){0.f, 0.f, 0.f, 0.f, 0.f, 0.f, 0.f, 0.f, 0.f, 0.f, 0.f, 0.f, 0.f, 0.f, 0.f, 0.f};
#pragma unroll
        for (int d0 = 0; d0 < 4; ++d0) { const bf16x8 kf = *(const LAS bf16x8*)(kp + 32 * d0); p[kt] = __builtin_amdgcn_mfma_f32_32x32x16_bf16(kf, qf[d0], p[kt], 0, 0, 0); } }
    { const int a = qi - 4 * hi;
#pragma unroll
        for (int r = 0; r < 4; ++r) { if (!(r > a)) p[0][r] = -INFINITY; if (!(r <= a)) p[4][r] = -INFINITY; }
#pragma unroll
        for (int r = 4; r < 16; ++r) p[4][r] = -INFINITY; }
    softmax5(p, sl2);
    f32x16 o[2];
#pragma unroll
    for (int d0 = 0; d0 < 2; ++d0) {
        o[d0] = (f32x16){0.f, 0.f, 0.f, 0.f, 0.f, 0.f, 0.f, 0.f, 0.f, 0.f, 0.f, 0.f, 0.f, 0.f, 0.f, 0.f};
        const LAS unsigned char* vp = lds + 160 * AS_KST + (32 * d0 + r32) * AS_VST + (4 * hi) * 2;
#pragma unroll
        for (int kt = 0; kt < 5; ++kt)
#pragma unroll
            for (int s2 = 0; s2 < 2; ++s2) { const v2u lo = *(const LAS v2u*)(vp + (32 * kt + 16 * s2) * 2), hv = *(const LAS v2u*)(vp + (32 * kt + 16 * s2 + 8) * 2);
                v4u w; w.x = lo.x; w.y = lo.y; w.z = hv.x; w.w = hv.y;
                o[d0] = __builtin_amdgcn_mfma_f32_32x32x16_bf16(packp(p[kt], s2), __builtin_bit_cast(bf16x8, w), o[d0], 0, 0, 0); }
    }
    LAS bf16* stg = (LAS bf16*)ostage;
#pragma unroll
    for (int d0 = 0; d0 < 2; ++d0)
#pragma unroll
        for (int r = 0; r < 16; ++r) stg[crow(r, hi) * 64 + 32 * d0 + r32] = (bf16)f2bf(o[d0][r]);
    asm volatile("s_waitcnt lgkmcnt(0)" ::: "memory");
#pragma unroll
    for (int i = 0; i < 4; ++i) { const int row = 8 * i + (lane >> 3), ch = lane & 7; const v4u v = *(const LAS v4u*)(stg + row * 64 + ch * 8);
        *(v4u*)(O + ((size_t)NP + 8 * b + (row & 7)) * DM + (4 * kvh + (row >> 3)) * HD + ch * 8) = v; }
}

template <bool LAST>
__device__ __forceinline__ void mini_gemm_resid(const bf16* A, const bf16* Bt, int K, int job, const float* bb  , float* Y, bf16* XBo, float* rssq) {
    const int tid = tid_fresh(), lane = tid & 63, wave = __builtin_amdgcn_readfirstlane(tid >> 6), l15 = lane & 15, l4 = lane >> 4;
    const int rb = job >> 2, pn = job & 3, row = NP + 16 * rb + l15;
    const bf16* ap = A + (size_t)row * K + 8 * l4;
    const bf16* bp0 = Bt + (size_t)(256 * pn + 32 * wave + l15) * K + 8 * l4;
    const bf16* bp1 = bp0 + (size_t)16 * K;
    f32x4 acc0 = (f32x4){0.f, 0.f, 0.f, 0.f}, acc1 = acc0;
    bf16x8 a[4], b0[4], b1[4], an[4], b0n[4], b1n[4];
#pragma unroll
    for (int j = 0; j < 4; ++j) { a[j] = *(const bf16x8*)(ap + 32 * j); b0[j] = *(const bf16x8*)(bp0 + 32 * j); b1[j] = *(const bf16x8*)(bp1 + 32 * j); }
    for (int k0 = 128; k0 <= K; k0 += 128) {
        if (k0 < K) {
#pragma unroll
            for (int j = 0; j < 4; ++j) { an[j] = *(const bf16x8*)(ap + k0 + 32 * j); b0n[j] = *(const bf16x8*)(bp0 + k0 + 32 * j); b1n[j] = *(const bf16x8*)(bp1 + k0 + 32 * j); } }
#pragma unroll
        for (int j = 0; j < 4; ++j) { acc0 = __builtin_amdgcn_mfma_f32_16x16x32_bf16(b0[j], a[j], acc0, 0, 0, 0); acc1 = __builtin_amdgcn_mfma_f32_16x16x32_bf16(b1[j], a[j], acc1, 0, 0, 0); }
#pragma unroll
        for (int j = 0; j < 4; ++j) { a[j] = an[j]; b0[j] = b0n[j]; b1[j] = b1n[j]; }
    }
    float ss = 0.f;
#pragma unroll
    for (int nb = 0; nb < 2; ++nb) { const size_t off = (size_t)row * DM + 256 * pn + 32 * wave + 16 * nb + 4 * l4; const f32x4 o = *(const f32x4*)(bb + off) + (nb ? acc1 : acc0);
        *(f32x4*)(Y + off) = o;
        if (!LAST) { ss += o[0] * o[0] + o[1] * o[1] + o[2] * o[2] + o[3] * o[3]; v2u w; w.x = cvt_pk_bf16(o[0], o[1]); w.y = cvt_pk_bf16(o[2], o[3]); *(v2u*)(XBo + off) = w; } }
    if (!LAST) { ss += __shfl_xor(ss, 16); ss += __shfl_xor(ss, 32); if (l4 == 0) atomicAdd(rssq + row, ss); }
}

__global__ void __launch_bounds__(512, 2) fwd_mega(Args args) {
    extern __shared__ __attribute__((aligned(16))) unsigned char lds_raw[];
    LAS unsigned char* lds = (LAS unsigned char*)lds_raw;
    const int G = gridDim.x, bx = blockIdx.x;
#define PHASE_IDS const int tid = tid_fresh(), lane = tid & 63, wave = __builtin_amdgcn_readfirstlane(tid >> 6); const int gw = vcu * 8 + wave, NGW = G * 8, gt = bx * 512 + tid, NGT = G * 512; (void)lane; (void)wave; (void)gw; (void)NGW; (void)gt; (void)NGT;
    const int vcu = (G % 8 == 0) ? (bx % 8) * (G / 8) + bx / 8 : bx;
    gu32* ctl = (gu32*)(KWS + WS_CTL);
    volatile LAS unsigned* MISC = (volatile LAS unsigned*)(lds + MISC_OFF);
    { const int tid0 = tid_fresh(); for (int u = tid0; u < (LDS_BYTES - LDSCTL_OFF) / 4; u += 512) ((LAS unsigned*)(lds + LDSCTL_OFF))[u] = 0u; }
    __syncthreads();
    XcdBarrier bar = xcd_barrier_post((unsigned*)(ctl + CW_BAR), MISC + 8);
#define GRID_BAR() xcd_barrier(bar)
#define XCD_BAR()  xcd_barrier(bar, true)

    for (int rep = 0; rep < REP_P0; ++rep) {
        PHASE_IDS
        unsigned char* ws = KWS; const float* x_p = KIN(0); const float* x_s = KIN(1); const float* mix_g = KIN(5); const float* w_s = KIN(9);
        bf16* Wsb = (bf16*)(ws + WS_WSB); f32x2* rope = (f32x2*)(ws + WS_ROPE); bf16* XB = (bf16*)(ws + WS_XB);
        convert_group<true>(0, gw, NGW, lds, wave, lane);
        f32x4 gg4[4];
        { const GAS f32x4* gr = (const GAS f32x4*)mix_g + lane;
#pragma unroll
            for (int j = 0; j < 4; ++j) gg4[j] = gr[64 * j]; }
        for (int m0 = 2 * gw; m0 < T; m0 += 2 * NGW) {
            f32x4 v[2][4]; float s[2];
#pragma unroll
            for (int r = 0; r < 2; ++r) { const int m = m0 + r; const float* xrow = (m < NP) ? x_p + (size_t)m * DM : x_s + (size_t)(m - NP) * DM; const GAS f32x4* xr = (const GAS f32x4*)xrow + lane;
#pragma unroll
                for (int j = 0; j < 4; ++j) v[r][j] = xr[64 * j]; }
#pragma unroll
            for (int r = 0; r < 2; ++r) { s[r] = 0.f;
#pragma unroll
                for (int j = 0; j < 4; ++j) s[r] += (v[r][j].x * v[r][j].x + v[r][j].y * v[r][j].y) + (v[r][j].z * v[r][j].z + v[r][j].w * v[r][j].w); }
#pragma unroll
            for (int r = 0; r < 2; ++r) { const float rstd = 1.0f / sqrtf(wave_sum(s[r]) * (1.f / DM) + EPS);
                GAS unsigned long long* o8 = (GAS unsigned long long*)(XB + (size_t)(m0 + r) * DM) + lane;
#pragma unroll
                for (int j = 0; j < 4; ++j) { const f32x4 gg = gg4[j]; o8[64 * j] = (unsigned long long)pk2(v[r][j].x * rstd * gg.x, v[r][j].y * rstd * gg.y) | ((unsigned long long)pk2(v[r][j].z * rstd * gg.z, v[r][j].w * rstd * gg.w) << 32); } }
        }
        for (int i = gt; i < 8 * 128 * 128; i += NGT) { const int s = i & 127, t = (i >> 7) & 127; Wsb[i] = (bf16)f2bf(s <= t ? w_s[i] : 0.f); }
        for (int i = gt; i < 2056 * 32; i += NGT) { const int pi = i >> 5, fi = i & 31; const double pos = (pi < SEQ) ? (double)pi : (double)(PAST + pi - SEQ);
            const double rev = pos * INVF[fi] * 0.15915494309189535; const float fr_ = (float)(rev - floor(rev));
            rope[i] = (f32x2){__builtin_amdgcn_cosf(fr_), __builtin_amdgcn_sinf(fr_)}; }
    }
    GRID_BAR();
    if (threadIdx.x == 0) MISC[10] = (xb_ld((unsigned*)(ctl + CW_BAR) + XB_MISM) == 0u && G == 256) ? 1u : 0u;

    for (int rep = 0; rep < REP_P1; ++rep) {
        unsigned char* ws = KWS;
        pg8::Gemm g{(bf16*)(ws + WS_XB), (bf16*)(ws + WS_WIN), NP, 4096, DM}; pg8::StaticOrder S; S.init(NP, 4096, G, bx);
        pg8::EpiGelu E{(bf16*)(ws + WS_U), (bf16*)(ws + WS_V), (float*)(ws + (rep < REP_P1 - 1 ? (size_t)768 * 1024 : CTL_LNS))};
        pg8::gemm_phase<pg8::EpiGelu, pg8::StaticOrder>(lds, g, S, E);
    }
    XCD_BAR();

    for (int rep = 0; rep < REP_P2; ++rep) {
        PHASE_IDS
        unsigned char* ws = KWS; float* out = KOUT; const float* ln_g = KIN(7); const float* ln_b = KIN(8); const float* w_s = KIN(9); const float* b_s = KIN(10);
        bf16* Ub = (bf16*)(ws + WS_U); bf16* Vb = (bf16*)(ws + WS_V); bf16* Wsb = (bf16*)(ws + WS_WSB); float* lnS = (float*)(ws + CTL_LNS);
        bf16* Uo = (rep < REP_P2 - 1) ? (bf16*)out : Ub;
        constexpr int RS = 80, WTILE = 128 * RS, WOFF = 8 * WTILE;
        const int l15 = lane & 15, l4 = lane >> 4, rl = lane >> 2, q4 = lane & 3;
        LAS unsigned char* wt = lds + wave * WTILE;
        v4u vraw[8]; f32x2 vst[8];
#define MIX_LOAD(unit_) do { const int c_ = (unit_) >> 3, g_ = (unit_) & 7; _Pragma("unroll") for (int i = 0; i < 8; ++i) { const size_t row_ = (size_t)c_ * 128 + rl + 16 * i; \
            vraw[i] = *(const v4u*)(Vb + row_ * SW + g_ * 256 + 32 * wave + q4 * 8); vst[i] = *(const f32x2*)(lnS + 2 * row_); } } while (0)
        const bool xmap = (G == 256); const int xq = bx & 7, li = bx >> 3;
#define MIX_UNIT(k_) (xmap ? ((((16 * xq + (li >> 3) + 4 * (k_)) << 3)) | (li & 7)) : bx + (k_) * G)
        int uk = 0; int unit = MIX_UNIT(0);
        if (unit < 1024) MIX_LOAD(unit);
        constexpr bool g_fixed = true;
        if (g_fixed) { const int gfix = xmap ? (li & 7) : (bx & 7);
            v4u wst[4];
#pragma unroll
            for (int q = 0; q < 4; ++q) { const int f = 8 * q + wave, mb = f >> 2, kk = f & 3; wst[q] = *(const v4u*)(Wsb + ((size_t)(gfix * 128 + 16 * mb + l15)) * 128 + 32 * kk + 8 * l4); }
#pragma unroll
            for (int q = 0; q < 4; ++q) *(LAS v4u*)(lds + WOFF + (8 * q + wave) * 1024 + lane * 16) = wst[q]; }
        f32x4 g0, g1, b0, b1; float bsv[8];
#define MIX_PARAMS(g_) do { const int cq_ = (g_) * 256 + 32 * wave + q4 * 8; g0 = *(const f32x4*)(ln_g + cq_); g1 = *(const f32x4*)(ln_g + cq_ + 4); b0 = *(const f32x4*)(ln_b + cq_); b1 = *(const f32x4*)(ln_b + cq_ + 4); \
            _Pragma("unroll") for (int mb = 0; mb < 8; ++mb) bsv[mb] = b_s[(g_) * 128 + 16 * mb + l15]; } while (0)
        if (g_fixed) MIX_PARAMS(xmap ? (li & 7) : (bx & 7));
        __syncthreads();
        for (; unit < 1024 && (!xmap || uk < 4); unit = MIX_UNIT(uk)) {
            ++uk; const int unext = (xmap && uk >= 4) ? 1024 : MIX_UNIT(uk);
            const int c = unit >> 3, g = unit & 7, R0 = c * 128, chw = g * 256 + 32 * wave;
            if (!g_fixed) MIX_PARAMS(g);
            {
#pragma unroll
                for (int i = 0; i < 8; ++i) { const float mu = vst[i].x * (1.f / SW), var = vst[i].y * (1.f / SW) - mu * mu, rstd = __builtin_amdgcn_rsqf(var + EPS); const v4u raw = vraw[i];
                    v4u w; w.x = pk2((bflo(raw.x) - mu) * rstd * g0[0] + b0[0], (bfhi(raw.x) - mu) * rstd * g0[1] + b0[1]); w.y = pk2((bflo(raw.y) - mu) * rstd * g0[2] + b0[2], (bfhi(raw.y) - mu) * rstd * g0[3] + b0[3]);
                    w.z = pk2((bflo(raw.z) - mu) * rstd * g1[0] + b1[0], (bfhi(raw.z) - mu) * rstd * g1[1] + b1[1]); w.w = pk2((bflo(raw.w) - mu) * rstd * g1[2] + b1[2], (bfhi(raw.w) - mu) * rstd * g1[3] + b1[3]);
                    *(LAS v4u*)(wt + (rl + 16 * i) * RS + q4 * 16) = w; }
            }
            v4u uraw[8];
#pragma unroll
            for (int i = 0; i < 8; ++i) uraw[i] = *(const v4u*)(Ub + (size_t)(R0 + rl + 16 * i) * SW + chw + q4 * 8);
            if (unext < 1024) MIX_LOAD(unext);
            f32x4 acc[8][2];
#pragma unroll
            for (int mb = 0; mb < 8; ++mb) { acc[mb][0] = (f32x4){0.f, 0.f, 0.f, 0.f}; acc[mb][1] = acc[mb][0]; }
#pragma unroll
            for (int kk = 0; kk < 4; ++kk) {
                bf16x8 vf[2];
#pragma unroll
                for (int nb = 0; nb < 2; ++nb) { const LAS bf16* p = (const LAS bf16*)(wt + (32 * kk + 8 * l4) * RS) + 16 * nb + l15;
                    v4u w; w.x = (unsigned)p[0] | ((unsigned)p[RS / 2] << 16); w.y = (unsigned)p[2 * (RS / 2)] | ((unsigned)p[3 * (RS / 2)] << 16); w.z = (unsigned)p[4 * (RS / 2)] | ((unsigned)p[5 * (RS / 2)] << 16); w.w = (unsigned)p[6 * (RS / 2)] | ((unsigned)p[7 * (RS / 2)] << 16);
                    vf[nb] = __builtin_bit_cast(bf16x8, w); }
#pragma unroll
                for (int mb = 0; mb < 8; ++mb) { if (32 * kk > 16 * mb + 15) continue;
                    const bf16x8 wf = g_fixed ? *(const LAS bf16x8*)(lds + WOFF + (mb * 4 + kk) * 1024 + lane * 16) : *(const bf16x8*)(Wsb + ((size_t)(g * 128 + 16 * mb + l15)) * 128 + 32 * kk + 8 * l4);
                    acc[mb][0] = __builtin_amdgcn_mfma_f32_16x16x32_bf16(vf[0], wf, acc[mb][0], 0, 0, 0); acc[mb][1] = __builtin_amdgcn_mfma_f32_16x16x32_bf16(vf[1], wf, acc[mb][1], 0, 0, 0); } }
#pragma unroll
            for (int mb = 0; mb < 8; ++mb) { const int t = 16 * mb + l15; const float bs = bsv[mb];
#pragma unroll
                for (int nb = 0; nb < 2; ++nb) { v2u w; w.x = pk2(acc[mb][nb][0] + bs, acc[mb][nb][1] + bs); w.y = pk2(acc[mb][nb][2] + bs, acc[mb][nb][3] + bs);
                    *(LAS v2u*)(wt + t * RS + (16 * nb + 4 * l4) * 2) = w; } }
#pragma unroll
            for (int i = 0; i < 8; ++i) { const v4u mx = *(const LAS v4u*)(wt + (rl + 16 * i) * RS + q4 * 16); const v4u u4 = uraw[i];
                v4u w; w.x = pk2(bflo(u4.x) * bflo(mx.x), bfhi(u4.x) * bfhi(mx.x)); w.y = pk2(bflo(u4.y) * bflo(mx.y), bfhi(u4.y) * bfhi(mx.y));
                w.z = pk2(bflo(u4.z) * bflo(mx.z), bfhi(u4.z) * bfhi(mx.z)); w.w = pk2(bflo(u4.w) * bflo(mx.w), bfhi(u4.w) * bfhi(mx.w));
                *(v4u*)(Uo + (size_t)(R0 + rl + 16 * i) * SW + chw + q4 * 8) = w; }
        }
#undef MIX_LOAD
#undef MIX_PARAMS
#undef MIX_UNIT
        if (wave < 2) {
            for (int item0 = (2 * bx + wave) * 64 + lane; item0 < 32768; item0 += 2 * G * 64) {
                const int item = xmap ? (((16 * xq) << 8) + li * 128 + wave * 64 + lane) : item0;
                const int b = item >> 8, cs = item & 255, g = cs >> 5, ch0 = cs * 8; const size_t r0 = (size_t)NP + 8 * b;
                v4u vr[8], ur[8]; f32x2 st8[8]; f32x4 wa[8], wb[4];
#pragma unroll
                for (int t = 0; t < 8; ++t) { st8[t] = *(const f32x2*)(lnS + 2 * (r0 + t)); vr[t] = *(const v4u*)(Vb + (r0 + t) * SW + ch0); }
                const f32x4 g0 = *(const f32x4*)(ln_g + ch0), g1 = *(const f32x4*)(ln_g + ch0 + 4), b0 = *(const f32x4*)(ln_b + ch0), b1 = *(const f32x4*)(ln_b + ch0 + 4);
                const f32x4 bsa = *(const f32x4*)(b_s + g * 128), bsb = *(const f32x4*)(b_s + g * 128 + 4);
#pragma unroll
                for (int t = 0; t < 8; ++t) { wa[t] = *(const f32x4*)(w_s + (size_t)(g * 128 + t) * 128); if (t >= 4) wb[t - 4] = *(const f32x4*)(w_s + (size_t)(g * 128 + t) * 128 + 4); }
#pragma unroll
                for (int t = 0; t < 8; ++t) ur[t] = *(const v4u*)(Ub + (r0 + t) * SW + ch0);
                float vn[8][8];
#pragma unroll
                for (int t = 0; t < 8; ++t) { const float mu = st8[t].x * (1.f / SW), var = st8[t].y * (1.f / SW) - mu * mu, rstd = __builtin_amdgcn_rsqf(var + EPS);
                    const v4u raw = vr[t];
                    float y[8]; y[0] = bflo(raw.x); y[1] = bfhi(raw.x); y[2] = bflo(raw.y); y[3] = bfhi(raw.y); y[4] = bflo(raw.z); y[5] = bfhi(raw.z); y[6] = bflo(raw.w); y[7] = bfhi(raw.w);
#pragma unroll
                    for (int j = 0; j < 8; ++j) vn[t][j] = (y[j] - mu) * rstd * (j < 4 ? g0[j & 3] : g1[j & 3]) + (j < 4 ? b0[j & 3] : b1[j & 3]);
                    float* so = out + O_SGUV + (r0 - NP + t) * SW + ch0;
                    *(f32x4*)so = (f32x4){vn[t][0], vn[t][1], vn[t][2], vn[t][3]}; *(f32x4*)(so + 4) = (f32x4){vn[t][4], vn[t][5], vn[t][6], vn[t][7]}; }
#pragma unroll
                for (int t = 0; t < 8; ++t) { float mx[8]; const float bs = t < 4 ? bsa[t & 3] : bsb[t & 3];
#pragma unroll
                    for (int j = 0; j < 8; ++j) mx[j] = bs;
#pragma unroll
                    for (int s2 = 0; s2 <= t; ++s2) { const float w = s2 < 4 ? wa[t][s2 & 3] : wb[(t - 4) & 3][s2 & 3];
#pragma unroll
                        for (int j = 0; j < 8; ++j) mx[j] += w * vn[s2][j]; }
                    const v4u uu2 = ur[t]; bf16* up = Uo + (r0 + t) * SW + ch0;
                    v4u w; w.x = pk2(bflo(uu2.x) * mx[0], bfhi(uu2.x) * mx[1]); w.y = pk2(bflo(uu2.y) * mx[2], bfhi(uu2.y) * mx[3]); w.z = pk2(bflo(uu2.z) * mx[4], bfhi(uu2.z) * mx[5]); w.w = pk2(bflo(uu2.w) * mx[6], bfhi(uu2.w) * mx[7]);
                    *(v4u*)up = w; }
            }
        }
    }
    XCD_BAR();

#if PROBE_P3NULL
    {
        unsigned char* ws = KWS;
        pg8::Gemm g{(bf16*)(ws + WS_U), (bf16*)(ws + WS_WOUT), NP, DM, SW}; pg8::StaticOrder S; S.init(NP, DM, G, bx);
        pg8::EpiNull2<(PROBE_P3NULL == 2)> E{(float*)(KOUT)};
        pg8::gemm_phase<pg8::EpiNull2<(PROBE_P3NULL == 2)>, pg8::StaticOrder>(lds, g, S, E);
    }
#endif
    for (int rep = 0; rep < REP_P3; ++rep) {
        unsigned char* ws = KWS; float* out = KOUT;
        pg8::Gemm g{(bf16*)(ws + WS_U), (bf16*)(ws + WS_WOUT), NP, DM, SW}; pg8::StaticOrder S; S.init(NP, DM, G, bx);
        pg8::EpiResid<0> E{KIN(0), KIN(1), out + O_Y, (bf16*)(ws + WS_XB), (float*)(ws + (rep < REP_P3 - 1 ? (size_t)768 * 1024 : CTL_RSS))};
        pg8::gemm_phase<pg8::EpiResid<0>, pg8::StaticOrder>(lds, g, S, E);
    }
    GRID_BAR();

#define FFN_LAYER(L, RSS_IN, RSS_OUT, LASTF) \
    for (int rep4 = 0; rep4 < ((L) == 0 ? REP_P4 : 1); ++rep4) { \
        unsigned char* ws = KWS; float* out = KOUT; float* rss = (float*)(ws + CTL_RSS); (void)rss; \
        pg8::Gemm g{(bf16*)(ws + WS_XB), (bf16*)(ws + ((L) ? WS_WUP1 : WS_WUP0)), T, UPW, DM}; pg8::StaticOrder S; S.init(T, UPW, G, bx); \
        pg8::EpiUpConv E{(bf16*)(ws + WS_G), RSS_IN, KIN(19) + (size_t)(L) * 3 * UPW, KIN(20) + (size_t)(L) * UPW, KIN(4) + (size_t)(L) * NBS * 2 * UPW, (float*)(ws + WS_HB), out + O_STP + (size_t)(L) * NBP * 2 * UPW, out + O_STS + (size_t)(L) * NBS * 2 * UPW, (LAS float*)(lds + XS_OFF), lds + XP_OFF}; \
        pg8::gemm_phase<pg8::EpiUpConv, pg8::StaticOrder>(lds, g, S, E); \
        if ((L) == 0) { const int busy = ((T / 256) * (UPW / 256)) % G; if (bx >= busy) { PHASE_IDS convert_group<false>(1, (bx - busy) * 8 + wave, (G - busy) * 8, lds, wave, lane); } __syncthreads(); } \
        else { const int busy = ((T / 256) * (UPW / 256)) % G; if (bx >= busy) { PHASE_IDS copy_old_cache(COPY_SPLIT, COPY_ITEMS, (bx - busy) * 512 + tid, (G - busy) * 512); } } \
    } \
    GRID_BAR(); \
    { \
        unsigned char* ws = KWS; float* out = KOUT; float* rss = (float*)(ws + CTL_RSS); (void)rss; \
        pg8::Gemm g{(bf16*)(ws + WS_G), (bf16*)(ws + ((L) ? WS_WDN1 : WS_WDN0)), NP, DM, DFF}; pg8::StaticOrder S; S.init(NP, DM, G, bx); \
        {   \
            PHASE_IDS \
            float* HB = (float*)(ws + WS_HB); bf16* Gb = (bf16*)(ws + WS_G); const float* cw = KIN(19) + (size_t)(L) * 3 * UPW; const float* cb = KIN(20) + (size_t)(L) * UPW; \
            pg8::Unit fu; \
            for (int ui = 0; S.next(ui, fu); ++ui) { const int pm = fu.pm; if ((pm & 7) == 0) continue; \
                  \
                f32x4 hb[2][2][4], wv[2][2][4]; \
                _Pragma("unroll") for (int it = 0; it < 2; ++it) { const int f = (tid + it * 512) * 4; if (it == 0 || tid < 192) { \
                    _Pragma("unroll") for (int bj = 0; bj < 2; ++bj) { const int c = bj * DFF + f; \
                        hb[it][bj][0] = *(const f32x4*)(HB + ((size_t)(pm - 1) * 4 + 2) * UPW + c); hb[it][bj][1] = *(const f32x4*)(HB + ((size_t)(pm - 1) * 4 + 3) * UPW + c); \
                        hb[it][bj][2] = *(const f32x4*)(HB + ((size_t)pm * 4 + 0) * UPW + c); hb[it][bj][3] = *(const f32x4*)(HB + ((size_t)pm * 4 + 1) * UPW + c); \
                        wv[it][bj][0] = *(const f32x4*)(cw + c); wv[it][bj][1] = *(const f32x4*)(cw + UPW + c); wv[it][bj][2] = *(const f32x4*)(cw + 2 * UPW + c); wv[it][bj][3] = *(const f32x4*)(cb + c); } } } \
                _Pragma("unroll") for (int it = 0; it < 2; ++it) { const int f = (tid + it * 512) * 4; if (it == 0 || tid < 192) { \
                    _Pragma("unroll") for (int t = 0; t < 2; ++t) { f32x4 cc[2]; \
                        _Pragma("unroll") for (int bj = 0; bj < 2; ++bj) cc[bj] = wv[it][bj][3] + wv[it][bj][2] * hb[it][bj][2 + t] + wv[it][bj][1] * hb[it][bj][1 + t] + wv[it][bj][0] * hb[it][bj][t]; \
                        f32x4 o; _Pragma("unroll") for (int x = 0; x < 4; ++x) o[x] = silu_f(cc[0][x]) * cc[1][x]; \
                        v2u w; w.x = pk2(o[0], o[1]); w.y = pk2(o[2], o[3]); *(v2u*)(Gb + (size_t)(pm * 256 + t) * DFF + f) = w; } } } } \
            asm volatile("s_waitcnt vmcnt(0)" ::: "memory"); __syncthreads(); \
        } \
        pg8::EpiResid<(LASTF) ? 2 : 1> E{nullptr, nullptr, out + O_Y, (bf16*)(ws + WS_XB), RSS_OUT}; \
        pg8::gemm_phase<pg8::EpiResid<(LASTF) ? 2 : 1>, pg8::StaticOrder>(lds, g, S, E); \
    }

#if REP_P4NULL
    {
        unsigned char* ws = KWS;
        pg8::Gemm g{(bf16*)(ws + WS_XB), (bf16*)(ws + WS_WUP0), T, UPW, DM}; pg8::StaticOrder S; S.init(T, UPW, G, bx);
        pg8::EpiNull E{(float*)(ws + WS_BIG + 100 * MiB)};
        pg8::gemm_phase<pg8::EpiNull, pg8::StaticOrder>(lds, g, S, E);
    }
#endif
    FFN_LAYER(0, rss, rss + T, false)
    GRID_BAR();

    for (int rep = 0; rep < REP_P7; ++rep) {
        unsigned char* ws = KWS;
        pg8::Gemm g{(bf16*)(ws + WS_XB), (bf16*)(ws + WS_WQKV), T, QKVW, DM}; pg8::StaticOrder S; S.init(T, QKVW, G, bx);
        pg8::EpiQKV E{(bf16*)(ws + WS_QO), (bf16*)(ws + WS_KN), (bf16*)(ws + WS_VT), (bf16*)(ws + WS_QKV), (float*)(ws + CTL_RSS) + T, KIN(13), KIN(14), (const f32x2*)(ws + WS_ROPE), KOUT};
        pg8::gemm_phase<pg8::EpiQKV, pg8::StaticOrder>(lds, g, S, E);
        { const int busy = ((T / 256) * (QKVW / 256)) % G; if (bx >= busy) { PHASE_IDS convert_group<false>(2, (bx - busy) * 8 + wave, (G - busy) * 8, lds, wave, lane); copy_old_cache(0, COPY_SPLIT, (bx - busy) * 512 + tid, (G - busy) * 512); } if (REP_P7 > 1) __syncthreads(); }
    }
    GRID_BAR();

    for (int rep = 0; rep < REP_P9; ++rep) {
        PHASE_IDS
        unsigned char* ws = KWS; const float* cache_k = KIN(2); const float* cache_v = KIN(3); const float* sinks = KIN(15);
        bf16* QKV = (bf16*)(ws + WS_QKV); bf16* QO = (bf16*)(ws + WS_QO); bf16* Kn = (bf16*)(ws + WS_KN); bf16* Vt = (bf16*)(ws + WS_VT);
        bf16* Oo = (rep < REP_P9 - 1) ? (bf16*)(ws + WS_BIG + 102 * MiB) : QO;
        {
            const bool xmap = (G == 256); const int xq = bx & 7, li = bx >> 3;
#define ATT_UNIT(k_) (xmap ? ((xq << 6) | (li + 32 * (k_))) : bx + (k_) * G)
            v4u kr[4], vr[4]; int uk = 0; int u = ATT_UNIT(0);
            if (u < 512) attn_unit_load(kr, vr, Kn, Vt, u >> 6, (u >> 4) & 3, u & 15, tid);
            for (; u < 512 && (!xmap || uk < 2); u = ATT_UNIT(uk)) {
                ++uk; const int unx = (xmap && uk >= 2) ? 512 : ATT_UNIT(uk);
                const int b = u >> 6, kvh = (u >> 4) & 3, qblk = u & 15;
                const int h = 4 * kvh + (wave >> 1); const float sl2 = sinks[h] * LOG2E;
                bf16x8 qa[4], qb[4];
                attn_q_load(qa, QO, b, h, qblk, 64 * (wave & 1), lane); attn_q_load(qb, QO, b, h, qblk, 64 * (wave & 1) + 32, lane);
                __syncthreads();
                attn_unit_store(lds, kr, vr, tid);
                __syncthreads();
                { const int un = (unx < 512) ? unx : u;
                  attn_unit_load(kr, vr, Kn, Vt, un >> 6, (un >> 4) & 3, un & 15, tid); }
                attn_sub_lds(lds, qa, Oo, sl2, b, h, qblk, 64 * (wave & 1), wave, lane);
                attn_sub_lds(lds, qb, Oo, sl2, b, h, qblk, 64 * (wave & 1) + 32, wave, lane);
            }
        }
        for (int sp0 = bx; sp0 < 256; sp0 += G) {
            const int sp = (G == 256) ? 32 * (bx & 7) + (bx >> 3) : sp0;
            const int b = sp >> 1, kvh0 = 2 * (sp & 1);
            bf16x8 qs[4]; float sl2s; attn_sample_q(qs, sl2s, QO, sinks, b, kvh0 + (wave & 1), lane);
            __syncthreads();
            attn_sample_stage2(lds, Kn, QKV, cache_k, cache_v, b, kvh0, tid);
            __syncthreads();
            if (wave < 2) attn_sample_lds(lds + wave * AS_UNIT, lds + AS_OOFF + wave * 4096, qs, sl2s, Oo, b, kvh0 + wave, lane);
        }
    }
    XCD_BAR();

    {
        unsigned char* ws = KWS; float* out = KOUT;
        pg8::Gemm g{(bf16*)(ws + WS_QO), (bf16*)(ws + WS_WO), NP, DM, DM}; pg8::StaticOrder S; S.init(NP, DM, G, bx);
        pg8::EpiResid<1> E{nullptr, nullptr, out + O_Y, (bf16*)(ws + WS_XB), (float*)(ws + CTL_RSS) + 2 * T};
        pg8::gemm_phase<pg8::EpiResid<1>, pg8::StaticOrder>(lds, g, S, E);
    }
    GRID_BAR();

    FFN_LAYER(1, rss + 2 * T, rss, true)
}

extern "C" void kernel_launch(void* const* d_in, const int* in_sizes, int n_in, void* d_out, int out_size, void* d_ws, size_t ws_size, hipStream_t stream) {
    static int grid = 0;
    if (grid == 0) {
        if (n_in != 22 || ws_size < WS_END) { fprintf(stderr, "kernel_launch: unexpected arguments (n_in %d, ws %zu)\n", n_in, ws_size); grid = -1; return; }
        int dev = 0, cus = 0;
        if (hipGetDevice(&dev) != hipSuccess || hipDeviceGetAttribute(&cus, hipDeviceAttributeMultiprocessorCount, dev) != hipSuccess) { grid = -1; return; }
        if (hipFuncSetAttribute((const void*)fwd_mega, hipFuncAttributeMaxDynamicSharedMemorySize, LDS_BYTES) != hipSuccess) { fprintf(stderr, "kernel_launch: hipFuncSetAttribute failed\n"); grid = -1; return; }
        int per_cu = 0;
        if (hipOccupancyMaxActiveBlocksPerMultiprocessor(&per_cu, (const void*)fwd_mega, 512, LDS_BYTES) != hipSuccess || per_cu < 1) fprintf(stderr, "kernel_launch: occupancy query reports %d blocks per CU\n", per_cu);
        (void)hipGetLastError();
        grid = cus & ~7;
        if (grid < 8) { grid = -1; return; }
    }
    if (grid < 0) return;
    (void)hipMemsetAsync((char*)d_ws + WS_CTL, 0, CTL_ZERO_BYTES, stream);
    Args a{};
    for (int i = 0; i < 22; ++i) a.in[i] = (const float*)d_in[i];
    a.out = (float*)d_out; a.ws = (unsigned char*)d_ws;
    hipLaunchKernelGGL(fwd_mega, dim3(grid), dim3(512), LDS_BYTES, stream, a);
}
```

Before: 981.1 us.

## Fold RMSNorm into GEMM epilogues, balance work order, restructure attention softmax

The mixer RMSNorm scaling is moved out of the input conversion and into the GELU GEMM epilogue, which reads per-row sum-of-squares through LDS DMA; the norm gain is folded into the converted weights. A balanced tile order for the up-conv and QKV GEMMs spreads sample-row tiles across idle workgroups, and the old-cache copy moves into sample attention stage 2. The attention path precomputes mask biases, reorders MFMA loops, defers softmax normalization to the output, and pads the staging buffer. Nontemporal loads, buffer-load DMA for the ride-along rows, and hoisted past-state loads in the conv epilogue are also added. Together these changes touch many parts of the kernel and carry correctness risk in indexing and in the moved work.

Measured after the change: 925.8 us. 1.06x faster.

```diff
diff --git a/kernel.hip b/kernel.hip
--- a/kernel.hip
+++ b/kernel.hip
@@ -107,11 +107,39 @@
     __device__ __forceinline__ void done(const Unit&) const {}
 };
 
+struct BalOrder {
+    StaticOrder so; bool xmap; int x, li, nN, per;
+    __device__ __forceinline__ void init(int M, int N, int G_, int c_) { so.init(M, N, G_, c_); xmap = (G_ == 256) && (M == T); x = c_ & 7; li = c_ >> 3; nN = N / BM; per = 8 * nN + nN / 2; }
+    __device__ __forceinline__ bool next(int i, Unit& u) const {
+        if (!xmap) return so.next(i, u);
+        const int j = i * 32 + li; if (j >= per) return false;
+        const int ns = nN / 2, rounds = (per + 31) / 32, lb = per - 32 * (rounds - 1), nsh = 32 - lb;
+        const int q = i * nsh + (li - lb);
+        if (li >= lb && q < ns) { const int s = ns * x + q; u.pm = NP / BM + s / nN; u.pn = s % nN; return true; }
+        const int b0 = (i * nsh < ns) ? i * nsh : ns, rem = ns - b0, d = li - lb;
+        const int before = b0 + ((d > 0 && rem > 0) ? (d < rem ? d : rem) : 0);
+        const int p = j - before; u.pm = 8 * x + (p & 7); u.pn = p >> 3;
+        return true;
+    }
+    __device__ __forceinline__ bool idle(int bx_, int G_, int& idx, int& nidle) const {
+        if (!xmap) { const int busy = so.nwg % G_; idx = bx_ - busy; nidle = G_ - busy; return bx_ >= busy; }
+        const int rounds = (per + 31) / 32, lb = per - 32 * (rounds - 1);
+        idx = x * (32 - lb) + (li - lb); nidle = 8 * (32 - lb); return li >= lb;
+    }
+    __device__ __forceinline__ void a_ready(const Unit&) const {}
+    __device__ __forceinline__ void done(const Unit&) const {}
+};
+
 
 struct EpiGelu {
     static constexpr bool FUSEX = false;
-    static constexpr bool WCOL = true, PDMA = false, PERM = true, PERMA = false, RIDE = true;
-    bf16_t* U; bf16_t* V; float* lnS;
+    static constexpr bool WCOL = true, PDMA = true, PERM = true, PERMA = false, RIDE = true;
+    bf16_t* U; bf16_t* V; float* lnS; const float* rss0; PG8_LAS unsigned char* xp;
+    __device__ __forceinline__ void pdma(PG8_LAS unsigned char* xp_, const Unit& u, int wid, int lane_) const {
+        const int lane = tid_fresh() & 63; (void)lane_;
+        if (wid == 4) __builtin_amdgcn_global_load_lds((const unsigned*)(rss0 + u.pm * BM + lane * 4), (PG8_LAS unsigned*)(xp_ + 4096), 16, 0, 0);
+        else if (wid == 5) __builtin_amdgcn_global_load_lds((const unsigned*)(rss0 + NP + 16 * u.pm + lane * 4), (PG8_LAS unsigned*)(xp_), 16, 0, 0);
+    }
     __device__ __forceinline__ void operator()(f32x4 (&acc)[2][2][4][2], const Unit& u, int wr, int wc, int fr, int fq) const {
         const bool isv = u.pn >= 8; bf16_t* base = isv ? V : U;
         const int colt = (u.pn & 7) * BM + wc * 64 + 8 * fq, row0 = u.pm * BM + wr * 64 + fr;
@@ -119,8 +147,9 @@
         for (int ai = 0; ai < 2; ++ai)
 #pragma unroll
             for (int m = 0; m < 4; ++m) { const int row = row0 + ai * HALF + m * 16; bf16_t* rowp = base + (size_t)row * SW + colt; float s = 0.f, q = 0.f;
-#pragma unroll
-                for (int bj = 0; bj < 2; ++bj) { f32x4 v0 = acc[ai][bj][m][0], v1 = acc[ai][bj][m][1];
+                const float rs = __builtin_amdgcn_rsqf(*(const PG8_LAS float*)(xp + 4096 + (row - u.pm * BM) * 4) * (1.0f / DM) + EPS);
+#pragma unroll
+                for (int bj = 0; bj < 2; ++bj) { f32x4 v0 = acc[ai][bj][m][0] * rs, v1 = acc[ai][bj][m][1] * rs;
                     { const f32x2 a = gelu_tanh2((f32x2){v0[0], v0[1]}), b = gelu_tanh2((f32x2){v0[2], v0[3]}), c = gelu_tanh2((f32x2){v1[0], v1[1]}), d = gelu_tanh2((f32x2){v1[2], v1[3]});
                       v0 = (f32x4){a.x, a.y, b.x, b.y}; v1 = (f32x4){c.x, c.y, d.x, d.y}; }
                     if (isv) {
@@ -133,7 +162,8 @@
     }
     __device__ __forceinline__ void extra(const f32x4 (&ax)[2], const Unit& u, int wr, int wc, int fr, int fq) const {
         const bool isv = u.pn >= 8; bf16_t* base = isv ? V : U; const int row = NP + 16 * u.pm + fr;
-        f32x4 v0 = ax[0], v1 = ax[1];
+        const float rsx = __builtin_amdgcn_rsqf(*(const PG8_LAS float*)(xp + fr * 4) * (1.0f / DM) + EPS);
+        f32x4 v0 = ax[0] * rsx, v1 = ax[1] * rsx;
         { const f32x2 a = gelu_tanh2((f32x2){v0[0], v0[1]}), b = gelu_tanh2((f32x2){v0[2], v0[3]}), c = gelu_tanh2((f32x2){v1[0], v1[1]}), d = gelu_tanh2((f32x2){v1[2], v1[3]});
           v0 = (f32x4){a.x, a.y, b.x, b.y}; v1 = (f32x4){c.x, c.y, d.x, d.y}; }
         u32x4 w; w.x = cvt_pk_bf16(v0[0], v0[1]); w.y = cvt_pk_bf16(v0[2], v0[3]); w.z = cvt_pk_bf16(v1[0], v1[1]); w.w = cvt_pk_bf16(v1[2], v1[3]);
@@ -394,6 +424,13 @@
             f32x4 w0[2], w1[2], w2[2], bb[2];
 #pragma unroll
             for (int bj = 0; bj < 2; ++bj) { const int o = bj * 512 + (wc * 32 + 8 * fq + 4 * n) * 4; w0[bj] = *(const PG8_LAS f32x4*)(xp + o); w1[bj] = *(const PG8_LAS f32x4*)(xp + 1024 + o); w2[bj] = *(const PG8_LAS f32x4*)(xp + 2048 + o); bb[bj] = *(const PG8_LAS f32x4*)(xp + 3072 + o); }
+            f32x4 sp2[2][2], sp3[2][2];
+            if (samp) {
+#pragma unroll
+                for (int ai = 0; ai < 2; ++ai)
+#pragma unroll
+                    for (int bj = 0; bj < 2; ++bj) { const int b = 32 * (u.pm - NP / BM) + 8 * (2 * ai + wr) + (fr >> 1);
+                        sp2[ai][bj] = *(const f32x4*)(past + ((size_t)b * 2 + 0) * UPW + bj * DFF + f0 + 4 * n); sp3[ai][bj] = *(const f32x4*)(past + ((size_t)b * 2 + 1) * UPW + bj * DFF + f0 + 4 * n); } }
 #pragma unroll
             for (int ai = 0; ai < 2; ++ai) { const int s = 2 * ai + wr;
                 f32x4 cc[2][4];
@@ -408,8 +445,7 @@
                     for (int x = 0; x < 4; ++x) { P2[x] = dpp_shr1(B2[x], v2[x]); P3[x] = dpp_shr1(B3[x], v3[x]); }
                     cc[bj][0] = bb[bj] + w2[bj] * v0 + w1[bj] * P3 + w0[bj] * P2;
                     cc[bj][1] = bb[bj] + w2[bj] * v1 + w1[bj] * v0 + w0[bj] * P3;
-                    if (samp) { const int b = 32 * (u.pm - NP / BM) + 8 * s + (fr >> 1);
-                        const f32x4 S2 = *(const f32x4*)(past + ((size_t)b * 2 + 0) * UPW + bj * DFF + f0 + 4 * n), S3 = *(const f32x4*)(past + ((size_t)b * 2 + 1) * UPW + bj * DFF + f0 + 4 * n);
+                    if (samp) { const f32x4 S2 = sp2[ai][bj], S3 = sp3[ai][bj];
                         if (!(fr & 1)) { cc[bj][0] = bb[bj] + w2[bj] * v0 + w1[bj] * S3 + w0[bj] * S2; cc[bj][1] = bb[bj] + w2[bj] * v1 + w1[bj] * v0 + w0[bj] * S3; } }
                     cc[bj][2] = bb[bj] + w2[bj] * v2 + w1[bj] * v1 + w0[bj] * v0;
                     cc[bj][3] = bb[bj] + w2[bj] * v3 + w1[bj] * v2 + w0[bj] * v1; }
@@ -467,11 +503,12 @@
     bf16x8 At[4][2], B0[2][2], B1[2][2];
     const char* cA = (const char*)g.A + (size_t)cur.pm * tstep; const char* cB = (const char*)g.Bt + (size_t)cur.pn * tstep;
     f32x4 accx[2]; bf16x8 axf[2]; const unsigned xlane = (unsigned)(fr * K + 8 * fq) * 2u; unsigned xrow = 0;
-#define PG8_XDMA(tile, xr) do { if (wid < 2) { const char* gp_ = (const char*)g.A + (size_t)(xr) + (size_t)(tile) * 128 + xlane + wid * 64; \
-        __builtin_amdgcn_global_load_lds((const unsigned*)gp_, (PG8_LAS unsigned*)(lds + XS_OFF + ((tile) & 3) * 2048 + wid * 1024), 16, 0, 0); } } while (0)
+    const unsigned xvoff = xlane + (unsigned)wid * 64u;
+#define PG8_XDMA(tile, xr) do { if (wid < 2) { \
+        __builtin_amdgcn_raw_ptr_buffer_load_lds(rsA, (PG8_LAS void*)(lds + XS_OFF + ((tile) & 3) * 2048 + wid * 1024), 16, xvoff, (unsigned)(xr) + (unsigned)(tile) * 128u, 0, 0); } } while (0)
     if constexpr (Epi::RIDE) { accx[0] = (f32x4){0.f, 0.f, 0.f, 0.f}; accx[1] = accx[0];
         xrow = (unsigned)(NP + 16 * cur.pm) * (unsigned)K * 2u; PG8_XDMA(0, xrow); PG8_XDMA(1, xrow); }
-#define PG8_XMMA(Bs) do { _Pragma("unroll") for (int n = 0; n < 2; ++n) _Pragma("unroll") for (int k = 0; k < 2; ++k) accx[n] = __builtin_amdgcn_mfma_f32_16x16x32_bf16(Bs[n][k], axf[k], accx[n], 0, 0, 0); } while (0)
+#define PG8_XMMA(Bs) do { _Pragma("unroll") for (int k = 0; k < 2; ++k) _Pragma("unroll") for (int n = 0; n < 2; ++n) accx[n] = __builtin_amdgcn_mfma_f32_16x16x32_bf16(Bs[n][k], axf[k], accx[n], 0, 0, 0); } while (0)
 #define PG8_RIDE_LD(tt) do { if constexpr (Epi::RIDE) { \
         axf[0] = *(const PG8_LAS bf16x8*)(lds + XS_OFF + ((tt) & 3) * 2048 + lane * 16); axf[1] = *(const PG8_LAS bf16x8*)(lds + XS_OFF + ((tt) & 3) * 2048 + 1024 + lane * 16); } } while (0)
 #define PG8_RIDE(tt) do { if constexpr (Epi::RIDE) { PG8_XMMA(B0); \
@@ -633,7 +670,7 @@
     const int nblk = m.N / 32, kb = item / nblk, nb = item % nblk, k0 = 64 * kb, n0 = 32 * nb;
     const int lk = lane >> 3, ln = 4 * (lane & 7);
 #pragma unroll
-    for (int i = 0; i < 8; ++i) t.v[i] = *(const f32x4*)(m.W + (size_t)(k0 + 8 * i + lk) * m.N + n0 + ln);
+    for (int i = 0; i < 8; ++i) t.v[i] = __builtin_nontemporal_load((const f32x4*)(m.W + (size_t)(k0 + 8 * i + lk) * m.N + n0 + ln));
     const float* gp = m.gk ? m.gk : m.W;
 #pragma unroll
     for (int i = 0; i < 8; ++i) t.gv[i] = gp[k0 + 8 * i + lk];
@@ -669,7 +706,7 @@
     int r = it;
     if (group == 0) {
         if (r < I_UP) { m = TMat{KIN(18), DM, UPW, (bf16*)(ws + WS_WUP0), KIN(17), 1}; return r; } r -= I_UP;
-        if (r < I_IN) { m = TMat{KIN(6), DM, 4096, (bf16*)(ws + WS_WIN), nullptr, 0}; return r; } r -= I_IN;
+        if (r < I_IN) { m = TMat{KIN(6), DM, 4096, (bf16*)(ws + WS_WIN), KIN(5), 0}; return r; } r -= I_IN;
         m = TMat{KIN(11), SW, DM, (bf16*)(ws + WS_WOUT), nullptr, 0}; return r;
     } else if (group == 1) {
         if (r < I_DN) { m = TMat{KIN(21), DFF, DM, (bf16*)(ws + WS_WDN0), nullptr, 0}; return r; } r -= I_DN;
@@ -704,7 +741,7 @@
         f32x4 kk[4], vv[4]; size_t oo[4];
 #pragma unroll
         for (int j = 0; j < 4; ++j) { int ii = i + j * nthr; if (ii >= i1) ii = i; const int c4 = ii & 63, r = ii >> 6, w = r % 120, b = r / 120; oo[j] = ((size_t)b * 128 + w) * 256 + c4 * 4;
-            kk[j] = *(const f32x4*)(cache_k + oo[j] + 8 * 256); vv[j] = *(const f32x4*)(cache_v + oo[j] + 8 * 256); }
+            kk[j] = __builtin_nontemporal_load((const f32x4*)(cache_k + oo[j] + 8 * 256)); vv[j] = __builtin_nontemporal_load((const f32x4*)(cache_v + oo[j] + 8 * 256)); }
 #pragma unroll
         for (int j = 0; j < 4; ++j) { *(f32x4*)(out + O_CKS + oo[j]) = kk[j]; *(f32x4*)(out + O_CVS + oo[j]) = vv[j]; } }
 }
@@ -754,45 +791,63 @@
 #pragma unroll
     for (int d0 = 0; d0 < 4; ++d0) qf[d0] = *(const bf16x8*)(Q + qrow * DM + h * HD + 16 * d0 + 8 * hi);
 }
-__device__ __forceinline__ void attn_sub_lds(LAS unsigned char* lds, const bf16x8 (&qf)[4], bf16* O, float sink_l2, int b, int h, int qblk, int q0s, int wave, int lane) {
+__device__ __forceinline__ float softmax5e(f32x16 (&p)[5], float sink_l2) {
+    float m = sink_l2;
+#pragma unroll
+    for (int kt = 0; kt < 5; ++kt)
+#pragma unroll
+        for (int r = 0; r < 16; ++r) m = fmaxf(m, p[kt][r]);
+    m = fmaxf(m, __shfl_xor(m, 32));
+    float sum = 0.f;
+#pragma unroll
+    for (int kt = 0; kt < 5; ++kt)
+#pragma unroll
+        for (int r = 0; r < 16; ++r) { const float e = __builtin_amdgcn_exp2f(p[kt][r] - m); p[kt][r] = e; sum += e; }
+    sum += __shfl_xor(sum, 32);
+    return 1.0f / (sum + __builtin_amdgcn_exp2f(sink_l2 - m));
+}
+__device__ __forceinline__ void attn_mask_bias(f32x16& mb0, f32x16& mb4, int lane) {
+    const int r32 = lane & 31, hi = lane >> 5, a = r32 - 4 * hi;
+#pragma unroll
+    for (int r = 0; r < 16; ++r) { const int c0 = (r & 3) + 8 * (r >> 2); mb0[r] = (c0 > a) ? 0.f : -INFINITY; mb4[r] = (c0 <= a) ? 0.f : -INFINITY; }
+}
+constexpr int A_OST = 144, A_OSTG = 32 * A_OST;
+__device__ __forceinline__ void attn_sub_lds(LAS unsigned char* lds, const bf16x8 (&qf)[4], const f32x16& mb0, const f32x16& mb4, bf16* O, float sink_l2, int b, int h, int qblk, int q0s, int wave, int lane) {
     const int r32 = lane & 31, hi = lane >> 5;
     f32x16 p[5];
 #pragma unroll
-    for (int kt = 0; kt < 5; ++kt) {
-        const LAS unsigned char* kp = lds + A_KOFF + (q0s + 32 * kt + r32) * A_KST + 16 * hi;
-        p[kt] = (f32x16){0.f, 0.f, 0.f, 0.f, 0.f, 0.f, 0.f, 0.f, 0.f, 0.f, 0.f, 0.f, 0.f, 0.f, 0.f, 0.f};
-#pragma unroll
-        for (int d0 = 0; d0 < 4; ++d0) { const bf16x8 kf = *(const LAS bf16x8*)(kp + 32 * d0); p[kt] = __builtin_amdgcn_mfma_f32_32x32x16_bf16(kf, qf[d0], p[kt], 0, 0, 0); }
-    }
-    { const int a = r32 - 4 * hi;
-#pragma unroll
-        for (int r = 0; r < 16; ++r) { const int c0 = (r & 3) + 8 * (r >> 2); if (!(c0 > a)) p[0][r] = -INFINITY; if (!(c0 <= a)) p[4][r] = -INFINITY; }
-        if (qblk == 0) {
-#pragma unroll
-            for (int kt = 0; kt < 4; ++kt) if (q0s + 32 * kt < 128) {
-#pragma unroll
-                for (int r = 0; r < 16; ++r) p[kt][r] = -INFINITY; } } }
-    softmax5(p, sink_l2);
+    for (int kt = 0; kt < 5; ++kt) p[kt] = kt == 0 ? mb0 : (kt == 4 ? mb4 : (f32x16){0.f, 0.f, 0.f, 0.f, 0.f, 0.f, 0.f, 0.f, 0.f, 0.f, 0.f, 0.f, 0.f, 0.f, 0.f, 0.f});
+#pragma unroll
+    for (int d0 = 0; d0 < 4; ++d0)
+#pragma unroll
+        for (int kt = 0; kt < 5; ++kt) { const bf16x8 kf = *(const LAS bf16x8*)(lds + A_KOFF + (q0s + 32 * kt + r32) * A_KST + 16 * hi + 32 * d0);
+            p[kt] = __builtin_amdgcn_mfma_f32_32x32x16_bf16(kf, qf[d0], p[kt], 0, 0, 0); }
+    if (qblk == 0) {
+#pragma unroll
+        for (int kt = 0; kt < 4; ++kt) if (q0s + 32 * kt < 128) {
+#pragma unroll
+            for (int r = 0; r < 16; ++r) p[kt][r] = -INFINITY; } }
+    const float rden = softmax5e(p, sink_l2);
     f32x16 o[2];
-#pragma unroll
-    for (int d0 = 0; d0 < 2; ++d0) {
-        o[d0] = (f32x16){0.f, 0.f, 0.f, 0.f, 0.f, 0.f, 0.f, 0.f, 0.f, 0.f, 0.f, 0.f, 0.f, 0.f, 0.f, 0.f};
-        const LAS unsigned char* vp = lds + A_VOFF + (32 * d0 + r32) * A_VST + (q0s + 4 * hi) * 2;
-#pragma unroll
-        for (int kt = 0; kt < 5; ++kt)
-#pragma unroll
-            for (int s = 0; s < 2; ++s) { const v2u lo = *(const LAS v2u*)(vp + (32 * kt + 16 * s) * 2), hh = *(const LAS v2u*)(vp + (32 * kt + 16 * s + 8) * 2);
+    o[0] = (f32x16){0.f, 0.f, 0.f, 0.f, 0.f, 0.f, 0.f, 0.f, 0.f, 0.f, 0.f, 0.f, 0.f, 0.f, 0.f, 0.f}; o[1] = o[0];
+#pragma unroll
+    for (int kt = 0; kt < 5; ++kt)
+#pragma unroll
+        for (int s = 0; s < 2; ++s) { const bf16x8 pf = packp(p[kt], s);
+#pragma unroll
+            for (int d0 = 0; d0 < 2; ++d0) { const LAS unsigned char* vp = lds + A_VOFF + (32 * d0 + r32) * A_VST + (q0s + 4 * hi) * 2;
+                const v2u lo = *(const LAS v2u*)(vp + (32 * kt + 16 * s) * 2), hh = *(const LAS v2u*)(vp + (32 * kt + 16 * s + 8) * 2);
                 v4u w; w.x = lo.x; w.y = lo.y; w.z = hh.x; w.w = hh.y;
-                o[d0] = __builtin_amdgcn_mfma_f32_32x32x16_bf16(packp(p[kt], s), __builtin_bit_cast(bf16x8, w), o[d0], 0, 0, 0); }
-    }
-    LAS bf16* stg = (LAS bf16*)(lds + A_OOFF + wave * 4096);
+                o[d0] = __builtin_amdgcn_mfma_f32_32x32x16_bf16(__builtin_bit_cast(bf16x8, w), pf, o[d0], 0, 0, 0); } }
+    LAS unsigned char* stg = lds + A_OOFF + wave * A_OSTG;
 #pragma unroll
     for (int d0 = 0; d0 < 2; ++d0)
 #pragma unroll
-        for (int r = 0; r < 16; ++r) stg[crow(r, hi) * 64 + 32 * d0 + r32] = (bf16)f2bf(o[d0][r]);
+        for (int g = 0; g < 4; ++g) { v2u w; w.x = cvt_pk_bf16(o[d0][4 * g] * rden, o[d0][4 * g + 1] * rden); w.y = cvt_pk_bf16(o[d0][4 * g + 2] * rden, o[d0][4 * g + 3] * rden);
+            *(LAS v2u*)(stg + r32 * A_OST + (32 * d0 + 8 * g + 4 * hi) * 2) = w; }
     asm volatile("s_waitcnt lgkmcnt(0)" ::: "memory");
 #pragma unroll
-    for (int i = 0; i < 4; ++i) { const int row = 8 * i + (lane >> 3), ch = lane & 7; const v4u v = *(const LAS v4u*)(stg + row * 64 + ch * 8);
+    for (int i = 0; i < 4; ++i) { const int row = 8 * i + (lane >> 3), ch = lane & 7; const v4u v = *(const LAS v4u*)(stg + row * A_OST + ch * 16);
         *(v4u*)(O + ((size_t)b * SEQ + 128 * qblk + q0s + row) * DM + h * HD + ch * 8) = v; }
     asm volatile("s_waitcnt lgkmcnt(0)" ::: "memory");
 }
@@ -865,15 +920,20 @@
     { const int j = tid >> 6, d = tid & 63; ((LAS bf16*)(lds + 160 * AS_KST + d * AS_VST))[128 + j] = Vs[((size_t)8 * b + j) * 256 + kvh * HD + d]; }
     if (tid < 384) { const int d = tid / 6, q = tid % 6; *(LAS v2u*)(lds + 160 * AS_KST + d * AS_VST + (136 + 4 * q) * 2) = (v2u){0u, 0u}; }
 }
-__device__ __forceinline__ void attn_sample_stage2(LAS unsigned char* lds, const bf16* Kn, const bf16* Vs, const float* ck, const float* cv, int b, int kvh0, int tid) {
+__device__ __forceinline__ void attn_sample_stage2(LAS unsigned char* lds, const bf16* Kn, const bf16* Vs, const float* ck, const float* cv, float* outp, int b, int kvh0, int tid) {
     f32x4 kx[2][4], vx[2][4]; v4u nk[2]; bf16 nv[2];
 #pragma unroll
     for (int uu = 0; uu < 2; ++uu) { const int kvh = kvh0 + uu;
 #pragma unroll
         for (int i = 0; i < 4; ++i) { const int c = tid + 512 * i, key = c >> 4, d4 = c & 15;
-            kx[uu][i] = *(const f32x4*)(ck + (((size_t)b * 128 + key) * NKV + kvh) * HD + 4 * d4); vx[uu][i] = *(const f32x4*)(cv + (((size_t)b * 128 + key) * NKV + kvh) * HD + 4 * d4); }
+            kx[uu][i] = __builtin_nontemporal_load((const f32x4*)(ck + (((size_t)b * 128 + key) * NKV + kvh) * HD + 4 * d4)); vx[uu][i] = __builtin_nontemporal_load((const f32x4*)(cv + (((size_t)b * 128 + key) * NKV + kvh) * HD + 4 * d4)); }
         { const int t6 = tid & 63, j = t6 >> 3, ch = t6 & 7; nk[uu] = *(const v4u*)(Kn + ((size_t)NP + 8 * b + j) * 256 + kvh * HD + ch * 8); }
         { const int j = tid >> 6, d = tid & 63; nv[uu] = Vs[((size_t)8 * b + j) * 256 + kvh * HD + d]; } }
+#pragma unroll
+    for (int uu = 0; uu < 2; ++uu) { const int kvh = kvh0 + uu;
+#pragma unroll
+        for (int i = 0; i < 4; ++i) { const int c = tid + 512 * i, key = c >> 4, d4 = c & 15;
+            if (key >= 8) { const size_t oo = (((size_t)b * 128 + key - 8) * NKV + kvh) * HD + 4 * d4; *(f32x4*)(outp + O_CKS + oo) = kx[uu][i]; *(f32x4*)(outp + O_CVS + oo) = vx[uu][i]; } } }
 #pragma unroll
     for (int uu = 0; uu < 2; ++uu) { LAS unsigned char* L = lds + uu * AS_UNIT;
 #pragma unroll
@@ -897,36 +957,36 @@
     const int r32 = lane & 31, hi = lane >> 5, qi = r32 & 7;
     f32x16 p[5];
 #pragma unroll
-    for (int kt = 0; kt < 5; ++kt) { const LAS unsigned char* kp = lds + (32 * kt + r32) * AS_KST + 16 * hi;
-        p[kt] = (f32x16){0.f, 0.f, 0.f, 0.f, 0.f, 0.f, 0.f, 0.f, 0.f, 0.f, 0.f, 0.f, 0.f, 0.f, 0.f, 0.f};
-#pragma unroll
-        for (int d0 = 0; d0 < 4; ++d0) { const bf16x8 kf = *(const LAS bf16x8*)(kp + 32 * d0); p[kt] = __builtin_amdgcn_mfma_f32_32x32x16_bf16(kf, qf[d0], p[kt], 0, 0, 0); } }
+    for (int kt = 0; kt < 5; ++kt) p[kt] = (f32x16){0.f, 0.f, 0.f, 0.f, 0.f, 0.f, 0.f, 0.f, 0.f, 0.f, 0.f, 0.f, 0.f, 0.f, 0.f, 0.f};
+#pragma unroll
+    for (int d0 = 0; d0 < 4; ++d0)
+#pragma unroll
+        for (int kt = 0; kt < 5; ++kt) { const bf16x8 kf = *(const LAS bf16x8*)(lds + (32 * kt + r32) * AS_KST + 16 * hi + 32 * d0); p[kt] = __builtin_amdgcn_mfma_f32_32x32x16_bf16(kf, qf[d0], p[kt], 0, 0, 0); }
     { const int a = qi - 4 * hi;
 #pragma unroll
         for (int r = 0; r < 4; ++r) { if (!(r > a)) p[0][r] = -INFINITY; if (!(r <= a)) p[4][r] = -INFINITY; }
 #pragma unroll
         for (int r = 4; r < 16; ++r) p[4][r] = -INFINITY; }
-    softmax5(p, sl2);
+    const float rden = softmax5e(p, sl2);
     f32x16 o[2];
-#pragma unroll
-    for (int d0 = 0; d0 < 2; ++d0) {
-        o[d0] = (f32x16){0.f, 0.f, 0.f, 0.f, 0.f, 0.f, 0.f, 0.f, 0.f, 0.f, 0.f, 0.f, 0.f, 0.f, 0.f, 0.f};
-        const LAS unsigned char* vp = lds + 160 * AS_KST + (32 * d0 + r32) * AS_VST + (4 * hi) * 2;
-#pragma unroll
-        for (int kt = 0; kt < 5; ++kt)
-#pragma unroll
-            for (int s2 = 0; s2 < 2; ++s2) { const v2u lo = *(const LAS v2u*)(vp + (32 * kt + 16 * s2) * 2), hv = *(const LAS v2u*)(vp + (32 * kt + 16 * s2 + 8) * 2);
+    o[0] = (f32x16){0.f, 0.f, 0.f, 0.f, 0.f, 0.f, 0.f, 0.f, 0.f, 0.f, 0.f, 0.f, 0.f, 0.f, 0.f, 0.f}; o[1] = o[0];
+#pragma unroll
+    for (int kt = 0; kt < 5; ++kt)
+#pragma unroll
+        for (int s2 = 0; s2 < 2; ++s2) { const bf16x8 pf = packp(p[kt], s2);
+#pragma unroll
+            for (int d0 = 0; d0 < 2; ++d0) { const LAS unsigned char* vp = lds + 160 * AS_KST + (32 * d0 + r32) * AS_VST + (4 * hi) * 2;
+                const v2u lo = *(const LAS v2u*)(vp + (32 * kt + 16 * s2) * 2), hv = *(const LAS v2u*)(vp + (32 * kt + 16 * s2 + 8) * 2);
                 v4u w; w.x = lo.x; w.y = lo.y; w.z = hv.x; w.w = hv.y;
-                o[d0] = __builtin_amdgcn_mfma_f32_32x32x16_bf16(packp(p[kt], s2), __builtin_bit_cast(bf16x8, w), o[d0], 0, 0, 0); }
-    }
-    LAS bf16* stg = (LAS bf16*)ostage;
+                o[d0] = __builtin_amdgcn_mfma_f32_32x32x16_bf16(__builtin_bit_cast(bf16x8, w), pf, o[d0], 0, 0, 0); } }
 #pragma unroll
     for (int d0 = 0; d0 < 2; ++d0)
 #pragma unroll
-        for (int r = 0; r < 16; ++r) stg[crow(r, hi) * 64 + 32 * d0 + r32] = (bf16)f2bf(o[d0][r]);
+        for (int g = 0; g < 4; ++g) { v2u w; w.x = cvt_pk_bf16(o[d0][4 * g] * rden, o[d0][4 * g + 1] * rden); w.y = cvt_pk_bf16(o[d0][4 * g + 2] * rden, o[d0][4 * g + 3] * rden);
+            *(LAS v2u*)(ostage + r32 * A_OST + (32 * d0 + 8 * g + 4 * hi) * 2) = w; }
     asm volatile("s_waitcnt lgkmcnt(0)" ::: "memory");
 #pragma unroll
-    for (int i = 0; i < 4; ++i) { const int row = 8 * i + (lane >> 3), ch = lane & 7; const v4u v = *(const LAS v4u*)(stg + row * 64 + ch * 8);
+    for (int i = 0; i < 4; ++i) { const int row = 8 * i + (lane >> 3), ch = lane & 7; const v4u v = *(const LAS v4u*)(ostage + row * A_OST + ch * 16);
         *(v4u*)(O + ((size_t)NP + 8 * b + (row & 7)) * DM + (4 * kvh + (row >> 3)) * HD + ch * 8) = v; }
 }
 
@@ -977,25 +1037,22 @@
         unsigned char* ws = KWS; const float* x_p = KIN(0); const float* x_s = KIN(1); const float* mix_g = KIN(5); const float* w_s = KIN(9);
         bf16* Wsb = (bf16*)(ws + WS_WSB); f32x2* rope = (f32x2*)(ws + WS_ROPE); bf16* XB = (bf16*)(ws + WS_XB);
         convert_group<true>(0, gw, NGW, lds, wave, lane);
-        f32x4 gg4[4];
-        { const GAS f32x4* gr = (const GAS f32x4*)mix_g + lane;
-#pragma unroll
-            for (int j = 0; j < 4; ++j) gg4[j] = gr[64 * j]; }
+        float* rss0 = (float*)(ws + CTL_RSS) + 3 * T;
         for (int m0 = 2 * gw; m0 < T; m0 += 2 * NGW) {
             f32x4 v[2][4]; float s[2];
 #pragma unroll
             for (int r = 0; r < 2; ++r) { const int m = m0 + r; const float* xrow = (m < NP) ? x_p + (size_t)m * DM : x_s + (size_t)(m - NP) * DM; const GAS f32x4* xr = (const GAS f32x4*)xrow + lane;
 #pragma unroll
-                for (int j = 0; j < 4; ++j) v[r][j] = xr[64 * j]; }
+                for (int j = 0; j < 4; ++j) v[r][j] = __builtin_nontemporal_load(xr + 64 * j); }
 #pragma unroll
             for (int r = 0; r < 2; ++r) { s[r] = 0.f;
 #pragma unroll
                 for (int j = 0; j < 4; ++j) s[r] += (v[r][j].x * v[r][j].x + v[r][j].y * v[r][j].y) + (v[r][j].z * v[r][j].z + v[r][j].w * v[r][j].w); }
 #pragma unroll
-            for (int r = 0; r < 2; ++r) { const float rstd = 1.0f / sqrtf(wave_sum(s[r]) * (1.f / DM) + EPS);
+            for (int r = 0; r < 2; ++r) { const float ssq = wave_sum(s[r]); if (lane == 0) rss0[m0 + r] = ssq;
                 GAS unsigned long long* o8 = (GAS unsigned long long*)(XB + (size_t)(m0 + r) * DM) + lane;
 #pragma unroll
-                for (int j = 0; j < 4; ++j) { const f32x4 gg = gg4[j]; o8[64 * j] = (unsigned long long)pk2(v[r][j].x * rstd * gg.x, v[r][j].y * rstd * gg.y) | ((unsigned long long)pk2(v[r][j].z * rstd * gg.z, v[r][j].w * rstd * gg.w) << 32); } }
+                for (int j = 0; j < 4; ++j) o8[64 * j] = (unsigned long long)pk2(v[r][j].x, v[r][j].y) | ((unsigned long long)pk2(v[r][j].z, v[r][j].w) << 32); }
         }
         for (int i = gt; i < 8 * 128 * 128; i += NGT) { const int s = i & 127, t = (i >> 7) & 127; Wsb[i] = (bf16)f2bf(s <= t ? w_s[i] : 0.f); }
         for (int i = gt; i < 2056 * 32; i += NGT) { const int pi = i >> 5, fi = i & 31; const double pos = (pi < SEQ) ? (double)pi : (double)(PAST + pi - SEQ);
@@ -1008,7 +1065,7 @@
     for (int rep = 0; rep < REP_P1; ++rep) {
         unsigned char* ws = KWS;
         pg8::Gemm g{(bf16*)(ws + WS_XB), (bf16*)(ws + WS_WIN), NP, 4096, DM}; pg8::StaticOrder S; S.init(NP, 4096, G, bx);
-        pg8::EpiGelu E{(bf16*)(ws + WS_U), (bf16*)(ws + WS_V), (float*)(ws + (rep < REP_P1 - 1 ? (size_t)768 * 1024 : CTL_LNS))};
+        pg8::EpiGelu E{(bf16*)(ws + WS_U), (bf16*)(ws + WS_V), (float*)(ws + (rep < REP_P1 - 1 ? (size_t)768 * 1024 : CTL_LNS)), (const float*)(ws + CTL_RSS) + 3 * T, lds + XP_OFF};
         pg8::gemm_phase<pg8::EpiGelu, pg8::StaticOrder>(lds, g, S, E);
     }
     XCD_BAR();
@@ -1132,19 +1189,20 @@
     for (int rep = 0; rep < REP_P3; ++rep) {
         unsigned char* ws = KWS; float* out = KOUT;
         pg8::Gemm g{(bf16*)(ws + WS_U), (bf16*)(ws + WS_WOUT), NP, DM, SW}; pg8::StaticOrder S; S.init(NP, DM, G, bx);
-        pg8::EpiResid<0> E{KIN(0), KIN(1), out + O_Y, (bf16*)(ws + WS_XB), (float*)(ws + (rep < REP_P3 - 1 ? (size_t)768 * 1024 : CTL_RSS))};
-        pg8::gemm_phase<pg8::EpiResid<0>, pg8::StaticOrder>(lds, g, S, E);
+        pg8::EpiResid<1> E{nullptr, nullptr, out + O_Y, (bf16*)(ws + WS_XB), (float*)(ws + (rep < REP_P3 - 1 ? (size_t)768 * 1024 : CTL_RSS))};
+        pg8::gemm_phase<pg8::EpiResid<1>, pg8::StaticOrder>(lds, g, S, E);
     }
     GRID_BAR();
 
 #define FFN_LAYER(L, RSS_IN, RSS_OUT, LASTF) \
     for (int rep4 = 0; rep4 < ((L) == 0 ? REP_P4 : 1); ++rep4) { \
         unsigned char* ws = KWS; float* out = KOUT; float* rss = (float*)(ws + CTL_RSS); (void)rss; \
-        pg8::Gemm g{(bf16*)(ws + WS_XB), (bf16*)(ws + ((L) ? WS_WUP1 : WS_WUP0)), T, UPW, DM}; pg8::StaticOrder S; S.init(T, UPW, G, bx); \
+        pg8::Gemm g{(bf16*)(ws + WS_XB), (bf16*)(ws + ((L) ? WS_WUP1 : WS_WUP0)), T, UPW, DM}; pg8::BalOrder S; S.init(T, UPW, G, bx); \
         pg8::EpiUpConv E{(bf16*)(ws + WS_G), RSS_IN, KIN(19) + (size_t)(L) * 3 * UPW, KIN(20) + (size_t)(L) * UPW, KIN(4) + (size_t)(L) * NBS * 2 * UPW, (float*)(ws + WS_HB), out + O_STP + (size_t)(L) * NBP * 2 * UPW, out + O_STS + (size_t)(L) * NBS * 2 * UPW, (LAS float*)(lds + XS_OFF), lds + XP_OFF}; \
-        pg8::gemm_phase<pg8::EpiUpConv, pg8::StaticOrder>(lds, g, S, E); \
-        if ((L) == 0) { const int busy = ((T / 256) * (UPW / 256)) % G; if (bx >= busy) { PHASE_IDS convert_group<false>(1, (bx - busy) * 8 + wave, (G - busy) * 8, lds, wave, lane); } __syncthreads(); } \
-        else { const int busy = ((T / 256) * (UPW / 256)) % G; if (bx >= busy) { PHASE_IDS copy_old_cache(COPY_SPLIT, COPY_ITEMS, (bx - busy) * 512 + tid, (G - busy) * 512); } } \
+        pg8::gemm_phase<pg8::EpiUpConv, pg8::BalOrder>(lds, g, S, E); \
+        int iidx, nidle; const bool idle = S.idle(bx, G, iidx, nidle); \
+        if ((L) == 0) { if (idle) { PHASE_IDS convert_group<false>(1, iidx * 8 + wave, nidle * 8, lds, wave, lane); } __syncthreads(); } \
+        (void)idle; \
     } \
     GRID_BAR(); \
     { \
@@ -1186,10 +1244,10 @@
 
     for (int rep = 0; rep < REP_P7; ++rep) {
         unsigned char* ws = KWS;
-        pg8::Gemm g{(bf16*)(ws + WS_XB), (bf16*)(ws + WS_WQKV), T, QKVW, DM}; pg8::StaticOrder S; S.init(T, QKVW, G, bx);
+        pg8::Gemm g{(bf16*)(ws + WS_XB), (bf16*)(ws + WS_WQKV), T, QKVW, DM}; pg8::BalOrder S; S.init(T, QKVW, G, bx);
         pg8::EpiQKV E{(bf16*)(ws + WS_QO), (bf16*)(ws + WS_KN), (bf16*)(ws + WS_VT), (bf16*)(ws + WS_QKV), (float*)(ws + CTL_RSS) + T, KIN(13), KIN(14), (const f32x2*)(ws + WS_ROPE), KOUT};
-        pg8::gemm_phase<pg8::EpiQKV, pg8::StaticOrder>(lds, g, S, E);
-        { const int busy = ((T / 256) * (QKVW / 256)) % G; if (bx >= busy) { PHASE_IDS convert_group<false>(2, (bx - busy) * 8 + wave, (G - busy) * 8, lds, wave, lane); copy_old_cache(0, COPY_SPLIT, (bx - busy) * 512 + tid, (G - busy) * 512); } if (REP_P7 > 1) __syncthreads(); }
+        pg8::gemm_phase<pg8::EpiQKV, pg8::BalOrder>(lds, g, S, E);
+        { int iidx, nidle; if (S.idle(bx, G, iidx, nidle)) { PHASE_IDS convert_group<false>(2, iidx * 8 + wave, nidle * 8, lds, wave, lane); } if (REP_P7 > 1) __syncthreads(); }
     }
     GRID_BAR();
 
@@ -1201,6 +1259,7 @@
         {
             const bool xmap = (G == 256); const int xq = bx & 7, li = bx >> 3;
 #define ATT_UNIT(k_) (xmap ? ((xq << 6) | (li + 32 * (k_))) : bx + (k_) * G)
+            f32x16 mb0, mb4; attn_mask_bias(mb0, mb4, lane);
             v4u kr[4], vr[4]; int uk = 0; int u = ATT_UNIT(0);
             if (u < 512) attn_unit_load(kr, vr, Kn, Vt, u >> 6, (u >> 4) & 3, u & 15, tid);
             for (; u < 512 && (!xmap || uk < 2); u = ATT_UNIT(uk)) {
@@ -1214,8 +1273,8 @@
                 __syncthreads();
                 { const int un = (unx < 512) ? unx : u;
                   attn_unit_load(kr, vr, Kn, Vt, un >> 6, (un >> 4) & 3, un & 15, tid); }
-                attn_sub_lds(lds, qa, Oo, sl2, b, h, qblk, 64 * (wave & 1), wave, lane);
-                attn_sub_lds(lds, qb, Oo, sl2, b, h, qblk, 64 * (wave & 1) + 32, wave, lane);
+                attn_sub_lds(lds, qa, mb0, mb4, Oo, sl2, b, h, qblk, 64 * (wave & 1), wave, lane);
+                attn_sub_lds(lds, qb, mb0, mb4, Oo, sl2, b, h, qblk, 64 * (wave & 1) + 32, wave, lane);
             }
         }
         for (int sp0 = bx; sp0 < 256; sp0 += G) {
@@ -1223,9 +1282,9 @@
             const int b = sp >> 1, kvh0 = 2 * (sp & 1);
             bf16x8 qs[4]; float sl2s; attn_sample_q(qs, sl2s, QO, sinks, b, kvh0 + (wave & 1), lane);
             __syncthreads();
-            attn_sample_stage2(lds, Kn, QKV, cache_k, cache_v, b, kvh0, tid);
+            attn_sample_stage2(lds, Kn, QKV, cache_k, cache_v, KOUT, b, kvh0, tid);
             __syncthreads();
-            if (wave < 2) attn_sample_lds(lds + wave * AS_UNIT, lds + AS_OOFF + wave * 4096, qs, sl2s, Oo, b, kvh0 + wave, lane);
+            if (wave < 2) attn_sample_lds(lds + wave * AS_UNIT, lds + AS_OOFF + wave * A_OSTG, qs, sl2s, Oo, b, kvh0 + wave, lane);
         }
     }
     XCD_BAR();
```
